# Performance work log

Hardware: AMD Instinct MI355X
Metric: run time of the kernel (lower is better)

## Reference

```python
"""Hybrid conditioned decoder trunk: 4 pre-norm residual layers over all SEQ positions.

Even layers: GLA (chunked gated linear attention) || sliding-window GQA with attention sinks.
Odd layers: differential attention || HGRN2 gated linear recurrence with state expansion.
Each mixer layer is followed by a gated ConvFFN (causal depthwise conv, width 3).
Every sub-layer is adaLN-modulated (shift, scale, gate) by a per-sequence vector c.
Inputs: x (BATCH, SEQ, D_MODEL) f32, c (BATCH, D_MODEL) f32, positions (BATCH, SEQ) int32, weights.
Output: (BATCH, SEQ, D_MODEL).
"""
import math
import jax, jax.numpy as jnp
from jax import lax
import numpy as np

D_MODEL = 1024
BATCH = 8
SEQ = 4096
DEPTH = 4

MIX_HALF = D_MODEL // 2
HEAD_DIM = 64
ROT_DIMS = HEAD_DIM // 4
ROPE_THETA = 500000.0
GLA_DK = 64
GLA_DV = 128
N_GLA_HEADS = MIX_HALF // GLA_DV
GLA_GATE_RANK = 16
GLA_GATE_NORMALIZER = 16.0
GLA_CHUNK = 64
N_SWA_HEADS = MIX_HALF // HEAD_DIM
N_SWA_KV_HEADS = 2
WINDOW = 128
N_DIFF_HEADS = MIX_HALF // (2 * HEAD_DIM)
Q_BLOCK = 128
HGRN_EXPAND = 128
N_HGRN_HEADS = MIX_HALF // HGRN_EXPAND
HGRN_DV = MIX_HALF // N_HGRN_HEADS
HGRN_CHUNK = 64
D_FF = 2816
CONV_WIDTH = 3
N_EVEN = (DEPTH + 1) // 2
N_ODD = DEPTH // 2
EVEN_SPLITS = (N_GLA_HEADS * GLA_DK, N_GLA_HEADS * GLA_DK, N_GLA_HEADS * GLA_DV, N_GLA_HEADS * GLA_DV,
               GLA_GATE_RANK, N_SWA_HEADS * HEAD_DIM, N_SWA_KV_HEADS * HEAD_DIM, N_SWA_KV_HEADS * HEAD_DIM)
ODD_SPLITS = (N_DIFF_HEADS * 2 * HEAD_DIM, N_DIFF_HEADS * 2 * HEAD_DIM, N_DIFF_HEADS * 2 * HEAD_DIM,
              N_HGRN_HEADS * HGRN_EXPAND, N_HGRN_HEADS * HGRN_EXPAND, N_HGRN_HEADS * HGRN_DV, N_HGRN_HEADS * HGRN_DV)


F32 = jnp.float32


def rms_norm(x, w, eps=1e-6):
    x32 = x.astype(F32)
    y = x32 * lax.rsqrt(jnp.mean(x32 * x32, axis=-1, keepdims=True) + eps)
    return (y * w.astype(F32)).astype(x.dtype)


def split_cols(t, sizes):
    idx = np.cumsum(np.array(sizes))[:-1].tolist()
    return jnp.split(t, idx, axis=-1)


def rope_tables(positions):
    inv_freq = ROPE_THETA ** (-jnp.arange(0, ROT_DIMS, 2, dtype=F32) / ROT_DIMS)
    ang = positions.astype(F32)[..., None] * inv_freq
    return jnp.cos(ang), jnp.sin(ang)


def apply_partial_rope(x, cos, sin):
    half = ROT_DIMS // 2
    shape = cos.shape[:2] + (1,) * (x.ndim - 3) + (half,)
    cs = cos.reshape(shape).astype(x.dtype)
    sn = sin.reshape(shape).astype(x.dtype)
    x1 = x[..., :half]
    x2 = x[..., half:ROT_DIMS]
    return jnp.concatenate([x1 * cs - x2 * sn, x2 * cs + x1 * sn, x[..., ROT_DIMS:]], axis=-1)


def gated_linear_chunked(q, k, v, log_g, chunk):
    """S_t = diag(exp(log_g_t)) S_{t-1} + k_t^T v_t ; o_t = q_t S_t (causal, inclusive).
    q, k, log_g: (B, S, H, dk); v: (B, S, H, dv) -> (B, S, H, dv). Chunkwise: exact
    intra-chunk pairwise decays plus an inter-chunk state carried over chunks."""
    bsz, seq, nh, dk = q.shape
    dv = v.shape[-1]
    n = seq // chunk

    def to_chunks(t):
        return t.reshape(bsz, n, chunk, nh, t.shape[-1]).transpose(1, 0, 3, 2, 4)

    qc, kc, vc = to_chunks(q), to_chunks(k), to_chunks(v)
    gc = to_chunks(log_g.astype(F32))
    causal = jnp.tril(jnp.ones((chunk, chunk), dtype=bool))[:, :, None]

    def step(state, inp):
        qb, kb, vb, gb = inp
        qb, kb, vb = qb.astype(F32), kb.astype(F32), vb.astype(F32)
        bcum = lax.cumsum(gb, axis=2)
        diff = bcum[:, :, :, None, :] - bcum[:, :, None, :, :]
        decay = jnp.exp(jnp.where(causal, diff, -jnp.inf))
        scores = jnp.einsum('bhik,bhjk,bhijk->bhij', qb, kb, decay)
        intra = jnp.einsum('bhij,bhjv->bhiv', scores, vb)
        inter = jnp.einsum('bhik,bhkv->bhiv', qb * jnp.exp(bcum), state)
        total = bcum[:, :, -1, :]
        state = state * jnp.exp(total)[..., None] + jnp.einsum(
            'bhjk,bhjv->bhkv', kb * jnp.exp(total[:, :, None, :] - bcum), vb)
        return state, intra + inter

    state0 = jnp.zeros((bsz, nh, dk, dv), F32)
    _, out = lax.scan(step, state0, (qc, kc, vc, gc))
    return out.transpose(1, 0, 3, 2, 4).reshape(bsz, seq, nh, dv).astype(v.dtype)


def sliding_window_sink_attention(q, k, v, sinks):
    """Causal sliding-window GQA (window WINDOW) with a learned sink logit per head,
    computed in banded blocks: each query block sees its own and the previous key block.
    q: (B, S, Hq, d); k, v: (B, S, Hkv, d); sinks: (Hq,)."""
    bsz, seq, hq, d = q.shape
    hkv = k.shape[2]
    grp = hq // hkv
    nb = seq // WINDOW
    qb = q.reshape(bsz, nb, WINDOW, hkv, grp, d)

    def with_prev(t):
        tb = t.reshape(bsz, nb, WINDOW, hkv, d)
        prev = jnp.concatenate([jnp.zeros_like(tb[:, :1]), tb[:, :-1]], axis=1)
        return jnp.concatenate([prev, tb], axis=2)

    kk, vv = with_prev(k), with_prev(v)
    s = jnp.einsum('bnqhgd,bnkhd->bnhgqk', qb, kk).astype(F32) * (d ** -0.5)
    qi = jnp.arange(WINDOW)[:, None] + WINDOW
    kj = jnp.arange(2 * WINDOW)[None, :]
    rel = qi - kj
    band = (rel >= 0) & (rel < WINDOW)
    blk = jnp.arange(nb)[:, None, None]
    mask = band[None] & ((blk > 0) | (kj >= WINDOW)[None])
    s = jnp.where(mask[None, :, None, None], s, -jnp.inf)
    sink = sinks.astype(F32).reshape(1, 1, hkv, grp, 1, 1)
    m = jnp.maximum(jnp.max(s, axis=-1, keepdims=True), sink)
    p = jnp.exp(s - m)
    p = p / (jnp.sum(p, axis=-1, keepdims=True) + jnp.exp(sink - m))
    o = jnp.einsum('bnhgqk,bnkhd->bnqhgd', p.astype(v.dtype), vv)
    return o.reshape(bsz, seq, hq, d)


def differential_attention(q, k, v, lam):
    """(softmax(q1 k1^T) - lam * softmax(q2 k2^T)) v, causal, swept over 128-query blocks.
    q, k: (B, S, H, 2, d); v: (B, S, H, 2d); lam: scalar f32."""
    bsz, seq, nh, _, d = q.shape
    nb = seq // Q_BLOCK
    qblocks = q.reshape(bsz, nb, Q_BLOCK, nh, 2, d).transpose(1, 0, 2, 3, 4, 5)
    kpos = jnp.arange(seq)
    scale = d ** -0.5

    def one_block(args):
        qb, n = args
        s = jnp.einsum('bqhmd,bkhmd->bhmqk', qb, k).astype(F32) * scale
        qpos = n * Q_BLOCK + jnp.arange(Q_BLOCK)
        s = jnp.where(kpos[None, :] <= qpos[:, None], s, -jnp.inf)
        p = jax.nn.softmax(s, axis=-1)
        a = p[:, :, 0] - lam * p[:, :, 1]
        return jnp.einsum('bhqk,bkhe->bqhe', a.astype(v.dtype), v)

    out = lax.map(one_block, (qblocks, jnp.arange(nb)))
    return out.transpose(1, 0, 2, 3, 4).reshape(bsz, seq, nh, v.shape[-1])


def even_mixer(h, w_in, gla_gate_w, gla_gate_b, gla_norm_w, swa_sinks, w_out, cos, sin):
    bsz, seq, _ = h.shape
    gq, gk, gv, gr, glr, sq, sk, sv = split_cols(h @ w_in, EVEN_SPLITS)
    gq = gq.reshape(bsz, seq, N_GLA_HEADS, GLA_DK) * (GLA_DK ** -0.5)
    gk = gk.reshape(bsz, seq, N_GLA_HEADS, GLA_DK)
    gv = gv.reshape(bsz, seq, N_GLA_HEADS, GLA_DV)
    log_a = jax.nn.log_sigmoid((glr @ gla_gate_w + gla_gate_b).astype(F32)) / GLA_GATE_NORMALIZER
    log_a = log_a.reshape(bsz, seq, N_GLA_HEADS, GLA_DK)
    o_gla = gated_linear_chunked(gq, gk, gv, log_a, GLA_CHUNK)
    o_gla = rms_norm(o_gla, gla_norm_w).reshape(bsz, seq, -1) * jax.nn.silu(gr)
    sq = apply_partial_rope(sq.reshape(bsz, seq, N_SWA_HEADS, HEAD_DIM), cos, sin)
    sk = apply_partial_rope(sk.reshape(bsz, seq, N_SWA_KV_HEADS, HEAD_DIM), cos, sin)
    sv = sv.reshape(bsz, seq, N_SWA_KV_HEADS, HEAD_DIM)
    o_swa = sliding_window_sink_attention(sq, sk, sv, swa_sinks).reshape(bsz, seq, -1)
    return jnp.concatenate([o_gla, o_swa], axis=-1) @ w_out


def odd_mixer(h, w_in, diff_lambda, diff_norm_w, lb, hgrn_norm_w, w_out, cos, sin, lam_init):
    bsz, seq, _ = h.shape
    dq, dk, dv, hq, hf, hi, hg = split_cols(h @ w_in, ODD_SPLITS)
    dq = apply_partial_rope(dq.reshape(bsz, seq, N_DIFF_HEADS, 2, HEAD_DIM), cos, sin)
    dk = apply_partial_rope(dk.reshape(bsz, seq, N_DIFF_HEADS, 2, HEAD_DIM), cos, sin)
    dv = dv.reshape(bsz, seq, N_DIFF_HEADS, 2 * HEAD_DIM)
    lv = diff_lambda.astype(F32)
    lam = jnp.exp(jnp.sum(lv[0] * lv[1])) - jnp.exp(jnp.sum(lv[2] * lv[3])) + lam_init
    o_diff = differential_attention(dq, dk, dv, lam)
    o_diff = rms_norm(o_diff, diff_norm_w).reshape(bsz, seq, -1) * (1.0 - lam_init)
    hq = (jax.nn.silu(hq) * (HGRN_EXPAND ** -0.5)).reshape(bsz, seq, N_HGRN_HEADS, HGRN_EXPAND)
    z = hf.astype(F32)
    log_f = jnp.logaddexp(jnp.log(lb), jnp.log1p(-lb) + jax.nn.log_sigmoid(z))
    k_in = (1.0 - lb) * jax.nn.sigmoid(-z)
    log_f = log_f.reshape(bsz, seq, N_HGRN_HEADS, HGRN_EXPAND)
    k_in = k_in.reshape(bsz, seq, N_HGRN_HEADS, HGRN_EXPAND)
    hi = hi.reshape(bsz, seq, N_HGRN_HEADS, HGRN_DV)
    o_h = gated_linear_chunked(hq, k_in, hi, log_f, HGRN_CHUNK)
    o_h = rms_norm(o_h, hgrn_norm_w).reshape(bsz, seq, -1) * jax.nn.silu(hg)
    return jnp.concatenate([o_diff, o_h], axis=-1) @ w_out


def conv_ffn(h, w_in, conv_w, conv_b, w_out):
    a, u = jnp.split(h @ w_in, 2, axis=-1)
    ap = jnp.pad(a, ((0, 0), (CONV_WIDTH - 1, 0), (0, 0)))
    a = ap[:, :-2] * conv_w[0] + ap[:, 1:-1] * conv_w[1] + ap[:, 2:] * conv_w[2] + conv_b
    return (jax.nn.silu(a) * u) @ w_out


def setup_inputs(seed: int = 0) -> dict:
    key = jax.random.key(seed)
    ks = jax.random.split(key, 32)

    def nrm(k, shape, s):
        return jax.random.normal(k, shape, F32) * s

    offsets = jax.random.randint(ks[2], (BATCH, 1), 0, 4096, dtype=jnp.int32)
    return {
        'x': nrm(ks[0], (BATCH, SEQ, D_MODEL), 1.0),
        'c': nrm(ks[1], (BATCH, D_MODEL), 1.0),
        'positions': offsets + jnp.arange(SEQ, dtype=jnp.int32)[None, :],
        'mod_w': nrm(ks[3], (DEPTH, D_MODEL, 6 * D_MODEL), 0.5 * D_MODEL ** -0.5),
        'mod_b': nrm(ks[4], (DEPTH, 6 * D_MODEL), 0.01),
        'norm_mix_w': 1.0 + nrm(ks[5], (DEPTH, D_MODEL), 0.02),
        'norm_ffn_w': 1.0 + nrm(ks[6], (DEPTH, D_MODEL), 0.02),
        'ev_w_in': nrm(ks[7], (N_EVEN, D_MODEL, sum(EVEN_SPLITS)), D_MODEL ** -0.5),
        'gla_gate_w': nrm(ks[8], (N_EVEN, GLA_GATE_RANK, N_GLA_HEADS * GLA_DK), GLA_GATE_RANK ** -0.5),
        'gla_gate_b': nrm(ks[9], (N_EVEN, N_GLA_HEADS * GLA_DK), 0.01),
        'gla_norm_w': 1.0 + nrm(ks[10], (N_EVEN, GLA_DV), 0.02),
        'swa_sinks': nrm(ks[11], (N_EVEN, N_SWA_HEADS), 1.0),
        'ev_w_out': nrm(ks[12], (N_EVEN, D_MODEL, D_MODEL), D_MODEL ** -0.5),
        'od_w_in': nrm(ks[13], (N_ODD, D_MODEL, sum(ODD_SPLITS)), D_MODEL ** -0.5),
        'diff_lambda': nrm(ks[14], (N_ODD, 4, HEAD_DIM), 0.1),
        'diff_norm_w': 1.0 + nrm(ks[15], (N_ODD, 2 * HEAD_DIM), 0.02),
        'hgrn_lb_logits': nrm(ks[16], (N_ODD, N_HGRN_HEADS * HGRN_EXPAND), 1.0),
        'hgrn_norm_w': 1.0 + nrm(ks[17], (N_ODD, HGRN_DV), 0.02),
        'od_w_out': nrm(ks[18], (N_ODD, D_MODEL, D_MODEL), D_MODEL ** -0.5),
        'ffn_w_in': nrm(ks[19], (DEPTH, D_MODEL, 2 * D_FF), D_MODEL ** -0.5),
        'ffn_conv_w': nrm(ks[20], (DEPTH, CONV_WIDTH, D_FF), CONV_WIDTH ** -0.5),
        'ffn_conv_b': nrm(ks[21], (DEPTH, D_FF), 0.01),
        'ffn_w_out': nrm(ks[22], (DEPTH, D_FF, D_MODEL), D_FF ** -0.5),
        'final_norm_w': 1.0 + nrm(ks[23], (D_MODEL,), 0.02),
    }


def reference(x, c, positions, mod_w, mod_b, norm_mix_w, norm_ffn_w, ev_w_in, gla_gate_w, gla_gate_b,
              gla_norm_w, swa_sinks, ev_w_out, od_w_in, diff_lambda, diff_norm_w, hgrn_lb_logits,
              hgrn_norm_w, od_w_out, ffn_w_in, ffn_conv_w, ffn_conv_b, ffn_w_out, final_norm_w):
    cos, sin = rope_tables(positions)
    lbs = lax.cumsum(jax.nn.softmax(hgrn_lb_logits.astype(F32), axis=0), axis=0)
    lbs = lbs - lbs[0:1]
    c_act = jax.nn.silu(c)
    for l in range(DEPTH):
        mod = (c_act @ mod_w[l] + mod_b[l])[:, None, :]
        sh1, sc1, g1, sh2, sc2, g2 = jnp.split(mod, 6, axis=-1)
        h = rms_norm(x, norm_mix_w[l]) * (1.0 + sc1) + sh1
        j = l // 2
        if l % 2 == 0:
            y = even_mixer(h, ev_w_in[j], gla_gate_w[j], gla_gate_b[j], gla_norm_w[j], swa_sinks[j],
                           ev_w_out[j], cos, sin)
        else:
            lam_init = 0.8 - 0.6 * math.exp(-0.3 * l)
            y = odd_mixer(h, od_w_in[j], diff_lambda[j], diff_norm_w[j], lbs[j], hgrn_norm_w[j],
                          od_w_out[j], cos, sin, lam_init)
        x = x + g1 * y
        h = rms_norm(x, norm_ffn_w[l]) * (1.0 + sc2) + sh2
        x = x + g2 * conv_ffn(h, ffn_w_in[l], ffn_conv_w[l], ffn_conv_b[l], ffn_w_out[l])
    return rms_norm(x, final_norm_w)
```

## Files before the change

### kernel.hip

```cpp
#include <hip/hip_runtime.h>
#include <hip/hip_cooperative_groups.h>
#include <hip/hip_bf16.h>
#include <cstdio>
#include <cstdint>
#include <cmath>
__device__ __forceinline__ int otid_() { int t = threadIdx.x; asm volatile("" : "+v"(t)); return t; }
namespace pg8 {
#define PG8_LAS __attribute__((address_space(3)))
typedef unsigned short bf16_t;
typedef short bf16x8 __attribute__((ext_vector_type(8)));
typedef float f32x4 __attribute__((ext_vector_type(4)));
typedef unsigned u32x4 __attribute__((ext_vector_type(4)));
constexpr int BM = 256, BK = 64, HALF = 128, HTB = HALF * BK * 2  , STAGE_BYTES = 8 * HTB, NXCD = 8, WGM = 8;

__host__ __device__ __forceinline__ int lds_byte(int r, int c) { const int st = (r >> 4) * 2 + (c >> 5), rr = r & 15, cc = c & 31, ob = rr * 64 + cc * 2; return st * 1024 + (ob ^ (((ob >> 9) & 1) << 5)); }
__host__ __device__ __forceinline__ void stage_rc(int b, int& R, int& C) { const int st = b / 1024, sb = b % 1024, swz = sb ^ (((sb >> 9) & 1) << 5); R = (st >> 1) * 16 + swz / 64; C = (st & 1) * 32 + (swz % 64) / 2; }
__host__ __device__ __forceinline__ int perm32(int rho) { const int n = rho >> 4, i = rho & 15; return 8 * (i >> 2) + 4 * n + (i & 3); }

struct Unit { int pm, pn; };
struct Gemm { const bf16_t* A; const bf16_t* Bt; int M, N, K; };

struct StaticOrder {
    int nM, nN, nwg, G, c;
    __host__ __device__ void init(int M, int N, int G_, int c_) { nM = M / BM; nN = N / BM; nwg = nM * nN; G = G_; c = c_; }
    __host__ __device__ bool next(int i, Unit& u) const {
        const long L = (long)i * G + c; if (L >= nwg) return false;
        int wgid = (int)L; { const int q = nwg / NXCD, r = nwg % NXCD, xcd = wgid % NXCD, off = wgid / NXCD; wgid = (xcd < r ? xcd * (q + 1) : r * (q + 1) + (xcd - r) * q) + off; }
        const int nig = WGM * nN, gid = wgid / nig, fm = gid * WGM, gsz = (nM - fm) < WGM ? (nM - fm) : WGM;
        u.pm = fm + ((wgid % nig) % gsz); u.pn = (wgid % nig) / gsz; return true;
    }
    __device__ __forceinline__ void a_ready(const Unit&) const {}
    __device__ __forceinline__ void done(const Unit&) const {}
};

__device__ __forceinline__ unsigned cvt_pk_bf16(float lo, float hi) { unsigned r; asm volatile("v_cvt_pk_bf16_f32 %0, %1, %2" : "=v"(r) : "v"(lo), "v"(hi)); return r; }
typedef float f32x2 __attribute__((ext_vector_type(2)));
template <class Epi, class Sched, bool ALIGN_EPI = false, bool SP2 = false>
__device__ __forceinline__ void gemm_phase(PG8_LAS unsigned char* lds, const Gemm g, const Sched& S, const Epi& E) {
    const int tid = otid_(), wid = __builtin_amdgcn_readfirstlane(tid >> 6), lane = tid & 63, wr = wid >> 2, wc = wid & 3, fr = lane & 15, fq = lane >> 4;
    const int K = g.K, nt = K / BK;
    unsigned voffA[2], voffB[2];
#pragma unroll
    for (int i = 0; i < 2; ++i) { int R, C; stage_rc(tid * 16 + i * 8192, R, C); const int Rb = Epi::PERM ? ((R & ~31) + perm32(R & 31)) : R;
        voffA[i] = (unsigned)(R * K + C) * 2u; voffB[i] = (unsigned)(Rb * K + C) * 2u; }
    const size_t kstep = (size_t)(BK * 2);
    const size_t hstep = (size_t)HALF * K * 2;
    const size_t tstep = 2 * hstep;
    const unsigned ldsw = (unsigned)wid * 1024u;
    const int aoff = lds_byte(wr * 64 + fr, fq * 8), boff = lds_byte(wc * 32 + fr, fq * 8);
#define PG8_SA(b, h) (((b) * 2 + (h)) * HTB)
#define PG8_SB(b, h) ((4 + (b) * 2 + (h)) * HTB)
#define PG8_STAGE(bufoff, gbase, voff) do { _Pragma("unroll") for (int _i = 0; _i < 2; ++_i) \
        __builtin_amdgcn_global_load_lds((const unsigned*)((const char*)(gbase) + (voff)[_i]), (PG8_LAS unsigned*)(lds + (bufoff) + ldsw + _i * 8192), 16, 0, 0); } while (0)
#define PG8_LDA(dst, b, h) do { _Pragma("unroll") for (int m = 0; m < 4; ++m) _Pragma("unroll") for (int k = 0; k < 2; ++k) dst[m][k] = *(const PG8_LAS bf16x8*)(lds + PG8_SA(b, h) + aoff + m * 2048 + k * 1024); } while (0)
#define PG8_LDB(dst, b, h) do { _Pragma("unroll") for (int n = 0; n < 2; ++n) _Pragma("unroll") for (int k = 0; k < 2; ++k) dst[n][k] = *(const PG8_LAS bf16x8*)(lds + PG8_SB(b, h) + boff + n * 2048 + k * 1024); } while (0)
#define PG8_MMA(ai, bj, At, Bt) do { __builtin_amdgcn_s_setprio(1); _Pragma("unroll") for (int m = 0; m < 4; ++m) _Pragma("unroll") for (int n = 0; n < 2; ++n) _Pragma("unroll") for (int k = 0; k < 2; ++k) \
        acc[ai][bj][m][n] = __builtin_amdgcn_mfma_f32_16x16x32_bf16(Bt[n][k], At[m][k], acc[ai][bj][m][n], 0, 0, 0); __builtin_amdgcn_s_setprio(0); } while (0)
#define PG8_WAIT_V(n) asm volatile("s_waitcnt vmcnt(" #n ")" ::: "memory")
#define PG8_WAIT_L(n) asm volatile("s_waitcnt lgkmcnt(" #n ")" ::: "memory")
#define PG8_BAR __builtin_amdgcn_s_barrier()
#define PG8_SCHED __builtin_amdgcn_sched_barrier(0)
    Unit cur, nxt; int ui = 0;
    if (!S.next(0, cur)) return;
    f32x4 acc[2][2][4][2];
#pragma unroll
    for (int a = 0; a < 2; ++a)
#pragma unroll
        for (int b = 0; b < 2; ++b)
#pragma unroll
            for (int m = 0; m < 4; ++m)
#pragma unroll
                for (int n = 0; n < 2; ++n) acc[a][b][m][n] = (f32x4){0.f, 0.f, 0.f, 0.f};
    bf16x8 At[4][2], B0[2][2], B1[2][2];
    const char* cA = (const char*)g.A + (size_t)cur.pm * tstep; const char* cB = (const char*)g.Bt + (size_t)cur.pn * tstep;
    S.a_ready(cur);
    if constexpr (SP2) {
        PG8_STAGE(PG8_SB(0, 0), cB, voffB); PG8_STAGE(PG8_SB(0, 1), cB + hstep, voffB); PG8_STAGE(PG8_SA(0, 0), cA, voffA); PG8_STAGE(PG8_SA(0, 1), cA + hstep, voffA);
        if (wr == 1) PG8_BAR;
        PG8_WAIT_V(2); PG8_BAR;
        PG8_STAGE(PG8_SB(1, 0), cB + kstep, voffB); PG8_STAGE(PG8_SA(1, 0), cA + kstep, voffA); PG8_STAGE(PG8_SB(1, 1), cB + hstep + kstep, voffB);
        PG8_WAIT_V(6); PG8_BAR;
    } else {
        PG8_STAGE(PG8_SB(0, 0), cB, voffB); PG8_STAGE(PG8_SA(0, 0), cA, voffA); PG8_STAGE(PG8_SB(0, 1), cB + hstep, voffB); PG8_STAGE(PG8_SA(0, 1), cA + hstep, voffA);
        if (wr == 1) PG8_BAR;
        PG8_WAIT_V(4); PG8_BAR;
        PG8_STAGE(PG8_SB(1, 0), cB + kstep, voffB); PG8_STAGE(PG8_SA(1, 0), cA + kstep, voffA); PG8_STAGE(PG8_SB(1, 1), cB + hstep + kstep, voffB);
        PG8_WAIT_V(6); PG8_BAR;
    }
    for (;;) {
        const bool has_next = S.next(ui + 1, nxt);
        const char* nA = has_next ? (const char*)g.A + (size_t)nxt.pm * tstep : cA; const char* nB = has_next ? (const char*)g.Bt + (size_t)nxt.pn * tstep : cB;
        for (int t = 0; t < nt; t += 2) {
            const bool last = (t == nt - 2);
            const char* a1 = cA + (size_t)(t + 1) * kstep;
            const char* a2 = last ? nA : cA + (size_t)(t + 2) * kstep; const char* b2 = last ? nB : cB + (size_t)(t + 2) * kstep;
            const char* a3 = a2 + kstep; const char* b3 = b2 + kstep;
            if (last && has_next) S.a_ready(nxt);
            if constexpr (SP2) {
            PG8_LDB(B0, 0, 0); PG8_LDB(B1, 0, 1); PG8_SCHED; PG8_LDA(At, 0, 0); PG8_STAGE(PG8_SA(1, 1), a1 + hstep, voffA);
            PG8_WAIT_V(8); PG8_WAIT_L(0); PG8_BAR; PG8_MMA(0, 0, At, B0); PG8_MMA(0, 1, At, B1); PG8_BAR; PG8_SCHED;
            PG8_LDA(At, 0, 1); PG8_STAGE(PG8_SB(0, 0), b2, voffB); PG8_STAGE(PG8_SB(0, 1), b2 + hstep, voffB); PG8_STAGE(PG8_SA(0, 0), a2, voffA);
            PG8_WAIT_V(8); PG8_WAIT_L(0); PG8_BAR; PG8_MMA(1, 0, At, B0); PG8_MMA(1, 1, At, B1); PG8_BAR; PG8_SCHED;
            PG8_LDB(B0, 1, 0); PG8_LDB(B1, 1, 1); PG8_SCHED; PG8_LDA(At, 1, 0); PG8_STAGE(PG8_SA(0, 1), a2 + hstep, voffA);
            PG8_WAIT_V(8); PG8_WAIT_L(0); PG8_BAR; PG8_MMA(0, 0, At, B0); PG8_MMA(0, 1, At, B1); PG8_BAR; PG8_SCHED;
            PG8_LDA(At, 1, 1); PG8_STAGE(PG8_SB(1, 0), b3, voffB); PG8_STAGE(PG8_SB(1, 1), b3 + hstep, voffB); PG8_STAGE(PG8_SA(1, 0), a3, voffA);
            PG8_WAIT_V(8); PG8_WAIT_L(0); PG8_BAR; PG8_MMA(1, 0, At, B0); PG8_MMA(1, 1, At, B1); PG8_BAR; PG8_SCHED;
            } else {
            PG8_LDB(B0, 0, 0); PG8_SCHED; PG8_LDA(At, 0, 0); PG8_STAGE(PG8_SA(1, 1), a1 + hstep, voffA);
            PG8_WAIT_L(8); PG8_BAR; PG8_WAIT_L(0); PG8_MMA(0, 0, At, B0); PG8_BAR; PG8_SCHED;
            PG8_LDB(B1, 0, 1); PG8_STAGE(PG8_SB(0, 0), b2, voffB);
            PG8_BAR; PG8_WAIT_L(0); PG8_MMA(0, 1, At, B1); PG8_BAR;
            PG8_LDA(At, 0, 1); PG8_STAGE(PG8_SA(0, 0), a2, voffA);
            PG8_BAR; PG8_WAIT_L(0); PG8_MMA(1, 0, At, B0); PG8_BAR; PG8_SCHED;
            PG8_STAGE(PG8_SB(0, 1), b2 + hstep, voffB);
            PG8_WAIT_V(6); PG8_BAR; PG8_MMA(1, 1, At, B1); PG8_BAR;
            PG8_LDB(B0, 1, 0); PG8_SCHED; PG8_LDA(At, 1, 0); PG8_STAGE(PG8_SA(0, 1), a2 + hstep, voffA);
            PG8_WAIT_L(8); PG8_BAR; PG8_WAIT_L(0); PG8_MMA(0, 0, At, B0); PG8_BAR; PG8_SCHED;
            PG8_LDB(B1, 1, 1); PG8_STAGE(PG8_SB(1, 0), b3, voffB);
            PG8_BAR; PG8_WAIT_L(0); PG8_MMA(0, 1, At, B1); PG8_BAR;
            PG8_LDA(At, 1, 1); PG8_STAGE(PG8_SA(1, 0), a3, voffA);
            PG8_BAR; PG8_WAIT_L(0); PG8_MMA(1, 0, At, B0); PG8_BAR; PG8_SCHED;
            PG8_STAGE(PG8_SB(1, 1), b3 + hstep, voffB);
            PG8_WAIT_V(6); PG8_BAR; PG8_MMA(1, 1, At, B1); PG8_BAR;
            }
        }
        if constexpr (ALIGN_EPI) { if (wr == 0) PG8_BAR; }
        if constexpr (!Epi::AFTER_DRAIN) { E(acc, cur, wr, wc, fr, fq); S.done(cur); }
        if (!has_next) break;
#pragma unroll
        for (int a = 0; a < 2; ++a)
#pragma unroll
            for (int b = 0; b < 2; ++b)
#pragma unroll
                for (int m = 0; m < 4; ++m)
#pragma unroll
                    for (int n = 0; n < 2; ++n) acc[a][b][m][n] = (f32x4){0.f, 0.f, 0.f, 0.f};
        cur = nxt; cA = nA; cB = nB; ++ui;
        if constexpr (ALIGN_EPI) { if (wr == 1) PG8_BAR; }
    }
    PG8_WAIT_V(0);
    if constexpr (!ALIGN_EPI) { if (wr == 0) PG8_BAR; }
    PG8_BAR;
    if constexpr (Epi::AFTER_DRAIN) { E.fused(acc, cur, wr, wc, fr, fq, lds, wid, lane); S.done(cur); }
#undef PG8_SA
#undef PG8_SB
#undef PG8_STAGE
#undef PG8_LDA
#undef PG8_LDB
#undef PG8_MMA
#undef PG8_WAIT_V
#undef PG8_WAIT_L
#undef PG8_BAR
#undef PG8_SCHED
}
}
#include <hip/hip_bf16.h>
namespace attn_body {
using bf16=__hip_bfloat16;
using bf16x8=__attribute__((ext_vector_type(8)))short;
using s16x4=__attribute__((ext_vector_type(4)))short;
using f32x16=__attribute__((ext_vector_type(16)))float;
using u32x4=__attribute__((ext_vector_type(4)))unsigned;
constexpr int BATCH=8,NHEAD=16,SEQ=4096,D=64,PITI=3584,PITO=1024;
constexpr int NW=8,QBLK=32,QB=QBLK*NW,KVBLK=64,NQB=SEQ/QB;
__device__ __forceinline__ int crow(int r,int hi){return (r&3)+8*(r>>2)+4*hi;}
#define SBAR() __builtin_amdgcn_sched_barrier(0)
__device__ __forceinline__ void cmask(f32x16&p0,f32x16&p1,int jb,int qrel,int hi){
  const float NEG=-INFINITY; int kb=64*jb+4*hi;
  #pragma unroll
  for(int r=0;r<16;++r){int kv=kb+(r&3)+8*(r>>2); if(kv>qrel)p0[r]=NEG; if(kv+32>qrel)p1[r]=NEG;}
}

constexpr int NSLOT=3, SLOTB=8192;
constexpr int LDS_K=0, LDS_V=NSLOT*SLOTB, LDS_WS=2*NSLOT*SLOTB, LDS_OST=LDS_WS+NW*64*4, LDS_BYTES=LDS_OST+NW*4096;
constexpr float C2=0.125f*1.4426950408889634f;
__device__ __forceinline__ void glds16(const void*gsrc,unsigned lds_dst){unsigned keep;
  asm volatile("s_mov_b32 %0, m0\n\ts_mov_b32 m0, %2\n\ts_nop 0\n\tglobal_load_lds_dwordx4 %1, off\n\ts_mov_b32 m0, %0":"=&s"(keep):"v"(gsrc),"s"(lds_dst):"memory");}
__device__ __forceinline__ float max3f(float a,float b,float c){float r;asm("v_max3_f32 %0, %1, %2, %3":"=v"(r):"v"(a),"v"(b),"v"(c));return r;}
__device__ __forceinline__ float max2f(float a,float b){float r;asm("v_max_f32_e32 %0, %1, %2":"=v"(r):"v"(a),"v"(b));return r;}
__device__ __forceinline__ float fadd_s(float a,float b){float r;asm("v_add_f32_e32 %0, %1, %2":"=v"(r):"v"(a),"v"(b));return r;}
__device__ __forceinline__ float fsub_s(float a,float b){float r;asm("v_sub_f32_e32 %0, %1, %2":"=v"(r):"v"(a),"v"(b));return r;}
typedef float f32x2_t __attribute__((ext_vector_type(2))); typedef __bf16 bf16x2_t __attribute__((ext_vector_type(2)));
__device__ __forceinline__ unsigned cvtpk_s(float lo,float hi){f32x2_t v={lo,hi};bf16x2_t b=__builtin_convertvector(v,bf16x2_t);return __builtin_bit_cast(unsigned,b);}
#define WAIT_BAR(N) asm volatile("s_waitcnt vmcnt(" #N ") lgkmcnt(0)\n\ts_barrier":::"memory")

__device__ __forceinline__ void qkt(f32x16&p0,f32x16&p1,const char*Kslot,const bf16x8*qr,const f32x16&negm,int r32,int hi){
  const char*kb=Kslot+hi*1024+r32*16;
  #pragma unroll
  for(int d0=0;d0<4;++d0){
    const bf16x8 b0=*reinterpret_cast<const bf16x8*>(kb+d0*2048);
    const bf16x8 b1=*reinterpret_cast<const bf16x8*>(kb+d0*2048+512);
    if(d0==0){p0=__builtin_amdgcn_mfma_f32_32x32x16_bf16(b0,qr[0],negm,0,0,0);p1=__builtin_amdgcn_mfma_f32_32x32x16_bf16(b1,qr[0],negm,0,0,0);}
    else{p0=__builtin_amdgcn_mfma_f32_32x32x16_bf16(b0,qr[d0],p0,0,0,0);p1=__builtin_amdgcn_mfma_f32_32x32x16_bf16(b1,qr[d0],p1,0,0,0);}}
}
typedef __attribute__((address_space(3))) const char* lds_cptr;
typedef short v4i16_t __attribute__((ext_vector_type(4)));
__device__ __forceinline__ void kload8(bf16x8*kf,lds_cptr kp){
  kf[0]=*(const __attribute__((address_space(3))) bf16x8*)(kp);      kf[1]=*(const __attribute__((address_space(3))) bf16x8*)(kp+512);
  kf[2]=*(const __attribute__((address_space(3))) bf16x8*)(kp+2048); kf[3]=*(const __attribute__((address_space(3))) bf16x8*)(kp+2560);
  kf[4]=*(const __attribute__((address_space(3))) bf16x8*)(kp+4096); kf[5]=*(const __attribute__((address_space(3))) bf16x8*)(kp+4608);
  kf[6]=*(const __attribute__((address_space(3))) bf16x8*)(kp+6144); kf[7]=*(const __attribute__((address_space(3))) bf16x8*)(kp+6656);
}
__device__ __forceinline__ void kload2(bf16x8*kf,lds_cptr kp,int j){ kf[2*j]=*(const __attribute__((address_space(3))) bf16x8*)(kp+j*2048); kf[2*j+1]=*(const __attribute__((address_space(3))) bf16x8*)(kp+j*2048+512); }
__device__ __forceinline__ s16x4 vtr(lds_cptr p){ return __builtin_bit_cast(s16x4,__builtin_amdgcn_ds_read_tr16_b64_v4i16((__attribute__((address_space(3))) v4i16_t*)p)); }
__device__ __forceinline__ float rowmax(const f32x16&p0,const f32x16&p1){
  float a=max3f(p0[0],p0[1],p1[0]),b=max3f(p0[2],p0[3],p1[1]);a=max3f(a,p1[2],p1[3]);
  #pragma unroll
  for(int r=4;r<16;r+=4){a=max3f(a,p0[r],p0[r+1]);b=max3f(b,p0[r+2],p0[r+3]);a=max3f(a,p1[r],p1[r+1]);b=max3f(b,p1[r+2],p1[r+3]);}
  const float m=max2f(a,b);
  auto rr=__builtin_amdgcn_permlane32_swap(__float_as_uint(m),__float_as_uint(m),false,false);
  return max2f(__uint_as_float(rr[0]),__uint_as_float(rr[1]));
}
__device__ __forceinline__ void pv(f32x16*o,int vb,bf16x8 pa0,bf16x8 pa1,bf16x8 pa2,bf16x8 pa3){
  #pragma unroll
  for(int d0=0;d0<2;++d0){s16x4 lo[4],hi[4];
    #pragma unroll
    for(int ks=0;ks<4;++ks){
      asm volatile("ds_read_b64_tr_b16 %0,%1 offset:%c2":"=&v"(lo[ks]):"v"(vb),"i"(d0*4096+ks*1024):"memory");
      asm volatile("ds_read_b64_tr_b16 %0,%1 offset:%c2":"=&v"(hi[ks]):"v"(vb),"i"(d0*4096+ks*1024+512):"memory");}
    asm volatile("s_waitcnt lgkmcnt(0)":::"memory");SBAR();
    #define PK(k) (bf16x8){lo[k][0],lo[k][1],lo[k][2],lo[k][3],hi[k][0],hi[k][1],hi[k][2],hi[k][3]}
    o[d0]=__builtin_amdgcn_mfma_f32_32x32x16_bf16(pa0,PK(0),o[d0],0,0,0);
    o[d0]=__builtin_amdgcn_mfma_f32_32x32x16_bf16(pa1,PK(1),o[d0],0,0,0);
    o[d0]=__builtin_amdgcn_mfma_f32_32x32x16_bf16(pa2,PK(2),o[d0],0,0,0);
    o[d0]=__builtin_amdgcn_mfma_f32_32x32x16_bf16(pa3,PK(3),o[d0],0,0,0);
    #undef PK
  }
}

#ifndef ATTN_STORE16
#define ATTN_STORE16(p,v) (*(u32x4*)(p)=(v))
#endif
template<int THRL> __device__ __forceinline__ void attn_unit(int b,int h,int qb,const bf16*Q,const bf16*__restrict__ K,const bf16*__restrict__ V,bf16*O,char*shm){
  const int tid=otid_(),lane=tid&63,r32=lane&31,hi=lane>>5; const int wid=__builtin_amdgcn_readfirstlane(tid>>6);
  const long rowbase=(long)b*SEQ; const int q0=qb*QB;
  const bf16*Qw=Q+(rowbase+q0+wid*QBLK)*PITI;
  const bf16*Kh=K+rowbase*PITI,*Vh=V+rowbase*PITI;
  const unsigned lds0=(unsigned)(uintptr_t)shm;
  float*wsf=(float*)(shm+LDS_WS)+wid*64;
  const bf16*ksrc=Kh+(long)lane*PITI+wid*8;
  const bf16*vsrc=Vh+(long)(16*(wid&3)+(lane>>2))*PITI+(wid>>2)*32+(lane&3)*8;
  const unsigned kdst=lds0+LDS_K+wid*1024, vdst=lds0+LDS_V+wid*1024;
  #define DMA_K(t,slot) glds16(ksrc+(long)(t)*KVBLK*PITI,(unsigned)__builtin_amdgcn_readfirstlane(kdst+(slot)))
  #define DMA_V(t,slot) glds16(vsrc+(long)(t)*KVBLK*PITI,(unsigned)__builtin_amdgcn_readfirstlane(vdst+(slot)))
  const int vb0=(int)(lds0+LDS_V)+((lane>>4)&1)*32+(lane&3)*8+(4*hi+((lane&15)>>2))*64;
  const char*Kbase=shm+LDS_K; bf16x8 kf[8];
  const lds_cptr shm3=(lds_cptr)shm; const lds_cptr kp0=shm3+LDS_K+hi*1024+r32*16; const lds_cptr vp0=shm3+LDS_V+((lane>>4)&1)*32+(lane&3)*8+(4*hi+((lane&15)>>2))*64;
  const int NT=(q0+QB)/KVBLK;
  DMA_K(0,0);DMA_V(0,0);DMA_K(1,SLOTB);
  bf16x8 qr[4];
  #pragma unroll
  for(int d0=0;d0<4;++d0)qr[d0]=*reinterpret_cast<const bf16x8*>(&Qw[(long)r32*PITI+d0*16+hi*8]);
  float mhat=0.f,l_reg=0.f;f32x16 o[2];o[0]=f32x16{};o[1]=f32x16{};f32x16 negm=f32x16{};asm volatile("":"+v"(negm));
  const int qrel=wid*QBLK+r32;
  #define CMASK(P0,P1,t) do{int jb_=(t)-(NT-4); if(jb_>=0)cmask(P0,P1,jb_,qrel,hi);}while(0)
  bool resc=false;
  #define START(P0,P1) do{ const float rm=rowmax(P0,P1); resc=false; \
    { const float dl=rm; mhat=fadd_s(mhat,dl); \
      _Pragma("unroll") for(int r=0;r<16;++r){P0[r]=fsub_s(P0[r],dl);P1[r]=fsub_s(P1[r],dl);} \
      _Pragma("unroll") for(int r=0;r<16;++r)negm[r]=-mhat; asm volatile("":"+v"(negm)); } \
    _Pragma("unroll") for(int r=0;r<16;++r)P0[r]=__builtin_amdgcn_exp2f(P0[r]); }while(0)
  #define RESC() do{ if(resc){ asm volatile("s_waitcnt lgkmcnt(0)":::"memory"); \
      _Pragma("unroll") for(int d_=0;d_<2;++d_) _Pragma("unroll") for(int r=0;r<16;++r)o[d_][r]*=wsf[crow(r,hi)]; } }while(0)
  f32x16 pA0,pA1,pB0,pB1;
  int sl_prev=0,sl_cur=0,sl_next=SLOTB;
  #define ROT() do{sl_prev=sl_cur;sl_cur=sl_next;sl_next=(sl_next==(NSLOT-1)*SLOTB)?0:sl_next+SLOTB;}while(0)
  DMA_K(2,2*SLOTB);
  WAIT_BAR(3);
  qkt(pA0,pA1,Kbase,qr,negm,r32,hi);asm volatile("s_nop 15\n\ts_nop 7":"+v"(pA0),"+v"(pA1));CMASK(pA0,pA1,0);
  START(pA0,pA1);
  _Pragma("unroll") for(int r=0;r<16;++r)pA1[r]=__builtin_amdgcn_exp2f(pA1[r]);
  WAIT_BAR(0);
  DMA_K(3,0);DMA_V(1,SLOTB);
  ROT();
  kload8(kf,kp0+sl_cur);
  WAIT_BAR(2);
  s16x4 vlo[8],vhi[8]; u32x4 pw0,pw1,pw2,pw3;
  #define PKW(P,B) cvtpk_s(P[B],P[B+1])
  #define PAF(k) __builtin_bit_cast(bf16x8,pw##k)
  #define VFR(i) (bf16x8){vlo[i][0],vlo[i][1],vlo[i][2],vlo[i][3],vhi[i][0],vhi[i][1],vhi[i][2],vhi[i][3]}
  #define PIN(x) asm volatile("":"+v"(x))
  #define MX3(a,b,c) __builtin_fmaxf(__builtin_fmaxf((a),(b)),(c))
  #define GAPA(MF,A0,A1,A2,A3,W0,W1,PW) do{ MF; sacc+=A0; sacc+=A1; sacc+=A2; sacc+=A3; PIN(sacc); W0; W1; PIN(PW); SBAR(); }while(0)
  #define EX(v) __builtin_amdgcn_exp2f(v)
  #define GAPB(MF,X,B) do{ MF; X[B]=EX(X[B]); X[B+1]=EX(X[B+1]); X[B+2]=EX(X[B+2]); X[B+3]=EX(X[B+3]); PIN(X); SBAR(); }while(0)
  #define VRD(i) do{ vlo[i]=vtr(vp_+(((i)>>2)*4096+((i)&3)*1024)); vhi[i]=vtr(vp_+(((i)>>2)*4096+((i)&3)*1024+512)); }while(0)
  #define KRD(G,j) do{ if(G){ kload2(kf,kp0+sl_next,j); SBAR(); } }while(0)
  #define STEP(C0,C1,P0,P1,t,GK,GV,GL) do{ SBAR(); \
    const lds_cptr vp_=vp0+sl_prev; \
    VRD(0); SBAR(); float sacc=(P0[0]+P0[1]); \
    GAPA(C0=__builtin_amdgcn_mfma_f32_32x32x16_bf16(kf[0],qr[0],negm,0,0,0), P0[2],P0[3],P0[4],P0[5],     pw0[0]=PKW(P0,0), pw0[1]=PKW(P0,2), pw0); \
    VRD(4); SBAR(); GAPA(C1=__builtin_amdgcn_mfma_f32_32x32x16_bf16(kf[1],qr[0],negm,0,0,0), P0[6],P0[7],P0[8],P0[9],     pw0[2]=PKW(P0,4), pw0[3]=PKW(P0,6), pw0); \
    VRD(1); SBAR(); GAPA(C0=__builtin_amdgcn_mfma_f32_32x32x16_bf16(kf[2],qr[1],C0,0,0,0),   P0[10],P0[11],P0[12],P0[13], pw1[0]=PKW(P0,8), pw1[1]=PKW(P0,10), pw1); \
    VRD(5); SBAR(); GAPA(C1=__builtin_amdgcn_mfma_f32_32x32x16_bf16(kf[3],qr[1],C1,0,0,0),   P0[14],P0[15],P1[0],P1[1],   pw1[2]=PKW(P0,12),pw1[3]=PKW(P0,14), pw1); \
    VRD(2); SBAR(); GAPA(C0=__builtin_amdgcn_mfma_f32_32x32x16_bf16(kf[4],qr[2],C0,0,0,0),   P1[2],P1[3],P1[4],P1[5],     pw2[0]=PKW(P1,0), pw2[1]=PKW(P1,2), pw2); \
    VRD(6); SBAR(); GAPA(C1=__builtin_amdgcn_mfma_f32_32x32x16_bf16(kf[5],qr[2],C1,0,0,0),   P1[6],P1[7],P1[8],P1[9],     pw2[2]=PKW(P1,4), pw2[3]=PKW(P1,6), pw2); \
    VRD(3); SBAR(); GAPA(C0=__builtin_amdgcn_mfma_f32_32x32x16_bf16(kf[6],qr[3],C0,0,0,0),   P1[10],P1[11],P1[12],P1[13], pw3[0]=PKW(P1,8), pw3[1]=PKW(P1,10), pw3); \
    VRD(7); SBAR(); GAPA(C1=__builtin_amdgcn_mfma_f32_32x32x16_bf16(kf[7],qr[3],C1,0,0,0),   P1[14],P1[15],0.f,0.f,       pw3[2]=PKW(P1,12),pw3[3]=PKW(P1,14), pw3); \
    l_reg+=sacc; \
    if(GK){DMA_K((t)+3,sl_cur);} if(GV){DMA_V((t)+1,sl_next);} \
    CMASK(C0,C1,t); \
    { float a=MX3(C0[0],C0[1],C1[0]),b=MX3(C0[2],C0[3],C1[1]); a=MX3(a,C1[2],C1[3]); \
      _Pragma("unroll") for(int r=4;r<16;r+=4){a=MX3(a,C0[r],C0[r+1]);b=MX3(b,C0[r+2],C0[r+3]);a=MX3(a,C1[r],C1[r+1]);b=MX3(b,C1[r+2],C1[r+3]);} \
      float rm=__builtin_fmaxf(a,b); { auto rr=__builtin_amdgcn_permlane32_swap(__float_as_uint(rm),__float_as_uint(rm),false,false); rm=__builtin_fmaxf(__uint_as_float(rr[0]),__uint_as_float(rr[1])); } \
      resc=false; \
      if(__builtin_expect(__any(rm>(float)THRL),0)){ const float dl=__builtin_fmaxf(rm,0.f); mhat+=dl; \
        _Pragma("unroll") for(int r=0;r<16;++r){C0[r]-=dl;C1[r]-=dl;} \
        _Pragma("unroll") for(int r=0;r<16;++r)negm[r]=-mhat; asm volatile("":"+v"(negm)); \
        const float f=__builtin_amdgcn_exp2f(-dl); l_reg*=f; if(hi==0)wsf[r32]=f; resc=true; } } \
    SBAR(); \
    GAPB(o[0]=__builtin_amdgcn_mfma_f32_32x32x16_bf16(PAF(0),VFR(0),o[0],0,0,0), C0,0); \
    GAPB(o[1]=__builtin_amdgcn_mfma_f32_32x32x16_bf16(PAF(0),VFR(4),o[1],0,0,0), C0,4); \
    KRD(GL,0); GAPB(o[0]=__builtin_amdgcn_mfma_f32_32x32x16_bf16(PAF(1),VFR(1),o[0],0,0,0), C0,8); \
    KRD(GL,1); GAPB(o[1]=__builtin_amdgcn_mfma_f32_32x32x16_bf16(PAF(1),VFR(5),o[1],0,0,0), C0,12); \
    KRD(GL,2); GAPB(o[0]=__builtin_amdgcn_mfma_f32_32x32x16_bf16(PAF(2),VFR(2),o[0],0,0,0), C1,0); \
    KRD(GL,3); GAPB(o[1]=__builtin_amdgcn_mfma_f32_32x32x16_bf16(PAF(2),VFR(6),o[1],0,0,0), C1,4); \
    GAPB(o[0]=__builtin_amdgcn_mfma_f32_32x32x16_bf16(PAF(3),VFR(3),o[0],0,0,0), C1,8); \
    GAPB(o[1]=__builtin_amdgcn_mfma_f32_32x32x16_bf16(PAF(3),VFR(7),o[1],0,0,0), C1,12); \
    }while(0)
  int t=1;
  #undef CMASK
  #define CMASK(P0,P1,t) do{}while(0)
  for(;t+5<NT;t+=2){
    STEP(pB0,pB1,pA0,pA1,t,true,true,true);     WAIT_BAR(2); RESC(); ROT();
    STEP(pA0,pA1,pB0,pB1,t+1,true,true,true);   WAIT_BAR(2); RESC(); ROT();
  }
  #undef CMASK
  #define CMASK(P0,P1,t) do{int jb_=(t)-(NT-4); if(jb_>=0)cmask(P0,P1,jb_,qrel,hi);}while(0)
  #define ENDW(tt) do{ if((tt)+3<NT){WAIT_BAR(2);} else if((tt)+2<NT){WAIT_BAR(1);} else {WAIT_BAR(0);} }while(0)
  for(;t+1<NT;t+=2){
    STEP(pB0,pB1,pA0,pA1,t,(t+3<NT),(t+1<NT),(t+1<NT));       ENDW(t);   RESC(); ROT();
    STEP(pA0,pA1,pB0,pB1,t+1,(t+4<NT),(t+2<NT),(t+2<NT));     ENDW(t+1); RESC(); ROT();
  }
  STEP(pB0,pB1,pA0,pA1,NT-1,false,false,false); RESC();
  { float sacc=pB0[0]+pB0[1]; _Pragma("unroll") for(int r=2;r<16;++r)sacc+=pB0[r]; _Pragma("unroll") for(int r=0;r<16;++r)sacc+=pB1[r]; l_reg+=sacc;
    pw0=(u32x4){PKW(pB0,0),PKW(pB0,2),PKW(pB0,4),PKW(pB0,6)};pw1=(u32x4){PKW(pB0,8),PKW(pB0,10),PKW(pB0,12),PKW(pB0,14)};pw2=(u32x4){PKW(pB1,0),PKW(pB1,2),PKW(pB1,4),PKW(pB1,6)};pw3=(u32x4){PKW(pB1,8),PKW(pB1,10),PKW(pB1,12),PKW(pB1,14)};
    SBAR(); pv(o,vb0+sl_cur,PAF(0),PAF(1),PAF(2),PAF(3)); }
  #undef PKW
  #undef PAF
  #undef VFR
  #undef PIN
  #undef MX3
  #undef GAPA
  #undef GAPB
  #undef EX
  #undef VRD
  #undef KRD
  #undef STEP
  #undef ENDW
  {auto rr=__builtin_amdgcn_permlane32_swap(__float_as_uint(l_reg),__float_as_uint(l_reg),false,false);l_reg=__uint_as_float(rr[0])+__uint_as_float(rr[1]);}
  if(hi==0)wsf[32+r32]=l_reg;asm volatile("s_waitcnt lgkmcnt(0)":::"memory");
  float rli[16];
  #pragma unroll
  for(int r=0;r<16;++r)rli[r]=__builtin_amdgcn_rcpf(wsf[32+crow(r,hi)]);
  bf16*Ow=O+(rowbase+q0+wid*QBLK)*PITO;
  { bf16*stg=(bf16*)(shm+LDS_OST)+wid*2048;
    #pragma unroll
    for(int r=0;r<16;++r){const int orow=crow(r,hi);
      #pragma unroll
      for(int d0=0;d0<2;++d0)stg[orow*64+d0*32+r32]=__float2bfloat16(o[d0][r]*rli[r]);}
    asm volatile("s_waitcnt lgkmcnt(0)":::"memory");
    #pragma unroll
    for(int i=0;i<4;++i){const int row=i*8+(lane>>3),ch=lane&7; const u32x4 v=*(const u32x4*)(stg+row*64+ch*8); ATTN_STORE16(Ow+(long)row*PITO+ch*8,v);} }
  asm volatile("s_waitcnt lgkmcnt(0)\n\ts_barrier":::"memory");
  #undef DMA_K
  #undef DMA_V
  #undef CMASK
  #undef START
  #undef RESC
  #undef ROT
}
constexpr int ATTN_LDS_BYTES=LDS_BYTES;
#undef SBAR
#undef WAIT_BAR
}

namespace cg = cooperative_groups;
typedef unsigned short bf16_t;
typedef float f32x4 __attribute__((ext_vector_type(4)));
typedef float f32x16 __attribute__((ext_vector_type(16)));
typedef unsigned u32x4 __attribute__((ext_vector_type(4)));
typedef unsigned u32x2 __attribute__((ext_vector_type(2)));
typedef short bf16x8 __attribute__((ext_vector_type(8)));
#define LAS3 __attribute__((address_space(3)))

constexpr int T_ = 32768, DM_ = 1024, SEQ_ = 4096, DFF_ = 2816;
constexpr int NTHR = 512;
constexpr int LDS_BYTES = 147456;
constexpr size_t MiB_ = 1u << 20;
constexpr size_t WS_MOD = 0, WS_COS = 1 * MiB_, WS_SIN = 2 * MiB_, WS_BAR = 3 * MiB_;
constexpr size_t WS_WIN = 4 * MiB_, WS_WOUT = 11 * MiB_, WS_FIN = 13 * MiB_, WS_FOUT = 24 * MiB_;
constexpr size_t WS_A = 32 * MiB_, WS_X2 = 96 * MiB_, WS_ST = 160 * MiB_, WS_TOT = 224 * MiB_, WS_R1 = 226 * MiB_, WS_END = 450 * MiB_;
constexpr size_t WS_HP = WS_ST, WS_HU = WS_ST + 12 * MiB_, WS_HA = WS_ST + 24 * MiB_;
constexpr float LOG2E_ = 1.4426950408889634f;
constexpr float QSCALE_ = 0.125f * 1.4426950408889634f;

struct Params {
    const float* x; const float* c; const int* positions; const float* mod_w; const float* mod_b; const float* norm_mix_w; const float* norm_ffn_w;
    const float* ev_w_in; const float* gla_gate_w; const float* gla_gate_b; const float* gla_norm_w; const float* swa_sinks; const float* ev_w_out;
    const float* od_w_in; const float* diff_lambda; const float* diff_norm_w; const float* hgrn_lb_logits; const float* hgrn_norm_w; const float* od_w_out;
    const float* ffn_w_in; const float* ffn_conv_w; const float* ffn_conv_b; const float* ffn_w_out; const float* final_norm_w;
    float* out; unsigned char* ws; unsigned long long pad[6];
};

__device__ __forceinline__ unsigned pk2(float lo, float hi) {
    typedef float f32x2_t __attribute__((ext_vector_type(2))); typedef __bf16 bf16x2_t __attribute__((ext_vector_type(2)));
    f32x2_t v = {lo, hi}; bf16x2_t b = __builtin_convertvector(v, bf16x2_t); return __builtin_bit_cast(unsigned, b);
}
__device__ __forceinline__ float bflo(unsigned u) { return __uint_as_float(u << 16); }
__device__ __forceinline__ float bfhi(unsigned u) { return __uint_as_float(u & 0xffff0000u); }
__device__ __forceinline__ float sigmoidf_(float x) { return __builtin_amdgcn_rcpf(1.f + __expf(-x)); }
__device__ __forceinline__ float siluf_(float x) { return x * __builtin_amdgcn_rcpf(1.f + __expf(-x)); }
__device__ __forceinline__ float wave_sum(float v) {
#pragma unroll
    for (int o = 1; o < 64; o <<= 1) v += __shfl_xor(v, o);
    return v;
}
__device__ __forceinline__ int crow_(int r, int hi) { return (r & 3) + 8 * (r >> 2) + 4 * hi; }

namespace pg8 {
struct EpiProj {
    static constexpr bool PERM = true, AFTER_DRAIN = false;
    bf16_t* O; int ldc; unsigned ropemask; unsigned scalemask; float scale; const float* cs; const float* sn;
    __device__ __forceinline__ void operator()(const f32x4 (&acc)[2][2][4][2], const Unit& u, int wr, int wc, int fr, int fq) const {
        const int row0 = u.pm * BM + wr * 64 + fr; const int col0 = u.pn * BM + wc * 32 + 8 * fq;
#pragma unroll
        for (int bj = 0; bj < 2; ++bj) {
            const int grp = u.pn * 2 + bj;
            const bool rope = ((ropemask >> grp) & 1u) && ((wc & 1) == 0);
            const float sc = ((scalemask >> grp) & 1u) ? scale : 1.f;
#pragma unroll
            for (int ai = 0; ai < 2; ++ai)
#pragma unroll
                for (int m = 0; m < 4; ++m) {
                    const int row = row0 + ai * HALF + m * 16;
                    f32x4 v0 = acc[ai][bj][m][0], v1 = acc[ai][bj][m][1];
                    if (rope) {
                        const f32x4 c0 = *(const f32x4*)(cs + (size_t)row * 8), c1 = *(const f32x4*)(cs + (size_t)row * 8 + 4);
                        const f32x4 s0 = *(const f32x4*)(sn + (size_t)row * 8), s1 = *(const f32x4*)(sn + (size_t)row * 8 + 4);
                        const float sg = (fq == 0) ? -1.f : 1.f;
#pragma unroll
                        for (int e = 0; e < 4; ++e) {
                            const float p0 = __shfl_xor(v0[e], 16), p1 = __shfl_xor(v1[e], 16);
                            const float r0 = v0[e] * c0[e] + sg * p0 * s0[e], r1 = v1[e] * c1[e] + sg * p1 * s1[e];
                            if (fq < 2) { v0[e] = r0; v1[e] = r1; }
                        }
                    }
                    v0 = v0 * sc; v1 = v1 * sc;
                    u32x4 w; w.x = pk2(v0[0], v0[1]); w.y = pk2(v0[2], v0[3]); w.z = pk2(v1[0], v1[1]); w.w = pk2(v1[2], v1[3]);
                    *(u32x4*)(O + (size_t)row * ldc + col0 + bj * HALF) = w;
                    asm volatile("" ::: "memory");
                }
        }
    }
};
struct EpiRes {
    static constexpr bool PERM = false, AFTER_DRAIN = false;
    const float* xin; float* xout; const float* gate;
    __device__ __forceinline__ void operator()(const f32x4 (&acc)[2][2][4][2], const Unit& u, int wr, int wc, int fr, int fq) const {
        const int col0 = u.pn * BM + wc * 32 + 4 * fq;
        const float* g = gate + (size_t)((u.pm * BM) >> 12) * 6144 + col0;
        f32x4 gv[2][2];
#pragma unroll
        for (int bj = 0; bj < 2; ++bj)
#pragma unroll
            for (int n = 0; n < 2; ++n) gv[bj][n] = *(const f32x4*)(g + bj * HALF + n * 16);
        const size_t off0 = (size_t)(u.pm * BM + wr * 64 + fr) * 1024 + col0;
        f32x4 xb[2][2][2];
#pragma unroll
        for (int bj = 0; bj < 2; ++bj)
#pragma unroll
            for (int n = 0; n < 2; ++n) xb[0][bj][n] = *(const f32x4*)(xin + off0 + bj * HALF + n * 16);
#pragma unroll
        for (int grp = 0; grp < 8; ++grp) {
            const int ai = grp >> 2, m = grp & 3;
            if (grp + 1 < 8) {
                const size_t offn = off0 + (size_t)(((grp + 1) >> 2) * HALF + ((grp + 1) & 3) * 16) * 1024;
#pragma unroll
                for (int bj = 0; bj < 2; ++bj)
#pragma unroll
                    for (int n = 0; n < 2; ++n) xb[(grp + 1) & 1][bj][n] = *(const f32x4*)(xin + offn + bj * HALF + n * 16);
            }
            const size_t off = off0 + (size_t)(ai * HALF + m * 16) * 1024;
#pragma unroll
            for (int bj = 0; bj < 2; ++bj)
#pragma unroll
                for (int n = 0; n < 2; ++n) *(f32x4*)(xout + off + bj * HALF + n * 16) = xb[grp & 1][bj][n] + gv[bj][n] * acc[ai][bj][m][n];
            asm volatile("" ::: "memory");
        }
    }
};
struct EpiFfn {
    static constexpr bool PERM = true, AFTER_DRAIN = false;
    bf16_t* G; float* HP; float* HU; float* HA; const float* cw; const float* cb;
    __device__ __forceinline__ void operator()(const f32x4 (&acc)[2][2][4][2], const Unit& u, int wr, int wc, int fr, int fq) const {
        const int ch0 = u.pn * 128 + wc * 32 + 8 * fq;
        f32x4 w0[2], w1[2], w2[2], bb[2];
#pragma unroll
        for (int n = 0; n < 2; ++n) { w0[n] = *(const f32x4*)(cw + ch0 + 4 * n); w1[n] = *(const f32x4*)(cw + DFF_ + ch0 + 4 * n); w2[n] = *(const f32x4*)(cw + 2 * DFF_ + ch0 + 4 * n); bb[n] = *(const f32x4*)(cb + ch0 + 4 * n); }
        const int lane = fr + 16 * fq;
        const int src1 = (lane & ~15) | ((fr + 15) & 15), src2 = (lane & ~15) | ((fr + 14) & 15);
#pragma unroll
        for (int ai = 0; ai < 2; ++ai) {
            const int seg = u.pm * 4 + ai * 2 + wr;
#pragma unroll
            for (int m = 0; m < 4; ++m) {
                const int row = u.pm * BM + ai * HALF + wr * 64 + m * 16 + fr;
                f32x4 val[2];
#pragma unroll
                for (int n = 0; n < 2; ++n) {
                    const f32x4 a = acc[ai][0][m][n];
                    f32x4 ap = (f32x4){0.f, 0.f, 0.f, 0.f};
                    if (m > 0) ap = acc[ai][0][m > 0 ? m - 1 : 0][n];
#pragma unroll
                    for (int e = 0; e < 4; ++e) {
                        const float t1 = (fr == 15) ? ap[e] : a[e];
                        const float t2 = (fr >= 14) ? ap[e] : a[e];
                        const float p1 = __shfl(t1, src1), p2 = __shfl(t2, src2);
                        val[n][e] = w2[n][e] * a[e] + w1[n][e] * p1 + w0[n][e] * p2 + bb[n][e];
                    }
                }
                const f32x4 u0 = acc[ai][1][m][0], u1 = acc[ai][1][m][1];
                f32x4 g0, g1;
#pragma unroll
                for (int e = 0; e < 4; ++e) { g0[e] = siluf_(val[0][e]) * u0[e]; g1[e] = siluf_(val[1][e]) * u1[e]; }
                u32x4 w; w.x = pk2(g0[0], g0[1]); w.y = pk2(g0[2], g0[3]); w.z = pk2(g1[0], g1[1]); w.w = pk2(g1[2], g1[3]);
                *(u32x4*)(G + (size_t)row * DFF_ + ch0) = w;
                if (m == 0 && fr < 2) {
                    const size_t ho = (size_t)(seg * 2 + fr) * DFF_ + ch0;
                    *(f32x4*)(HP + ho) = val[0]; *(f32x4*)(HP + ho + 4) = val[1];
                    *(f32x4*)(HU + ho) = u0; *(f32x4*)(HU + ho + 4) = u1;
                }
                if (m == 3 && fr >= 14) {
                    const size_t ho = (size_t)(seg * 2 + (fr - 14)) * DFF_ + ch0;
                    *(f32x4*)(HA + ho) = acc[ai][0][3][0]; *(f32x4*)(HA + ho + 4) = acc[ai][0][3][1];
                }
                asm volatile("" ::: "memory");
            }
        }
    }
};
}

struct Ctx { Params p; unsigned char* lds; int tid, lane, wave, gw, ngw; };

__device__ __forceinline__ void phase_prologue(const Ctx& C) {
    const Params& p = C.p;
    float* cact = (float*)C.lds;
    float* red = (float*)(C.lds + 32768);
    float* mod = (float*)(p.ws + WS_MOD);
    const int tid = C.tid;
    for (int i = tid; i < 8192; i += NTHR) { const float c = p.c[i]; cact[i] = c / (1.f + __expf(-c)); }
    __syncthreads();
    const int col = tid & 63, kp = tid >> 6;
    for (int g = blockIdx.x; g < 384; g += gridDim.x) {
        const int l = g / 96, j = (g % 96) * 64 + col;
        const float* w = p.mod_w + (size_t)l * 1024 * 6144 + (size_t)(kp * 128) * 6144 + j;
        float a0 = 0.f, a1 = 0.f, a2 = 0.f, a3 = 0.f, a4 = 0.f, a5 = 0.f, a6 = 0.f, a7 = 0.f;
        const float* ca = cact + kp * 128;
#pragma unroll 8
        for (int k = 0; k < 128; ++k) {
            const float wv = w[(size_t)k * 6144];
            a0 += ca[k] * wv; a1 += ca[1024 + k] * wv; a2 += ca[2048 + k] * wv; a3 += ca[3072 + k] * wv;
            a4 += ca[4096 + k] * wv; a5 += ca[5120 + k] * wv; a6 += ca[6144 + k] * wv; a7 += ca[7168 + k] * wv;
        }
        float* r = red + (kp * 8) * 64 + col;
        r[0] = a0; r[64] = a1; r[128] = a2; r[192] = a3; r[256] = a4; r[320] = a5; r[384] = a6; r[448] = a7;
        __syncthreads();
        { const int b = tid >> 6; float s = 0.f;
#pragma unroll
          for (int kk = 0; kk < 8; ++kk) s += red[(kk * 8 + b) * 64 + col];
          mod[(size_t)(l * 8 + b) * 6144 + j] = s + p.mod_b[l * 6144 + j]; }
        __syncthreads();
    }
    float* cs = (float*)(p.ws + WS_COS); float* sn = (float*)(p.ws + WS_SIN);
    const float invf[8] = {1.0f, 0.1939227432012558f, 0.03760603070259094f, 0.007292664609849453f, 0.0014142135623842478f, 0.00027424818836152554f, 5.3182957344688475e-05f, 1.0313385246263351e-05f};
    for (int r = blockIdx.x * NTHR + tid; r < T_; r += gridDim.x * NTHR) {
        const float pos = (float)p.positions[r];
        f32x4 c4[2], s4[2];
#pragma unroll
        for (int i = 0; i < 8; ++i) {
            const float ang = pos * invf[i];
            const double xr = (double)ang * 0.15915494309189535;
            const float f = (float)(xr - rint(xr));
            c4[i >> 2][i & 3] = __builtin_amdgcn_cosf(f); s4[i >> 2][i & 3] = __builtin_amdgcn_sinf(f);
        }
        *(f32x4*)(cs + (size_t)r * 8) = c4[0]; *(f32x4*)(cs + (size_t)r * 8 + 4) = c4[1];
        *(f32x4*)(sn + (size_t)r * 8) = s4[0]; *(f32x4*)(sn + (size_t)r * 8 + 4) = s4[1];
    }
}

__device__ __forceinline__ void tr_item(const float* W, int Nsrc, int srccol0, bf16_t* WT, int K, int dstrow0, int k0, float* scr, int lane) {
#pragma unroll 8
    for (int i = 0; i < 32; ++i) { const int kk = 2 * i + (lane >> 5); scr[kk * 33 + (lane & 31)] = W[(size_t)(k0 + kk) * Nsrc + srccol0 + (lane & 31)]; }
    asm volatile("s_waitcnt lgkmcnt(0)" ::: "memory");
    const int c = lane & 7;
#pragma unroll
    for (int j = 0; j < 4; ++j) { const int n = (lane >> 3) + 8 * j; const float* s = scr + (8 * c) * 33 + n;
        u32x4 o; o.x = pk2(s[0 * 33], s[1 * 33]); o.y = pk2(s[2 * 33], s[3 * 33]); o.z = pk2(s[4 * 33], s[5 * 33]); o.w = pk2(s[6 * 33], s[7 * 33]);
        *(u32x4*)(WT + (size_t)(dstrow0 + n) * K + k0 + 8 * c) = o; }
    asm volatile("s_waitcnt lgkmcnt(0)" ::: "memory");
}
__device__ __forceinline__ void phase_convert(const Ctx& C, int l) {
    const Params& p = C.p; const int j = l >> 1; const bool even = !(l & 1);
    float* scr = (float*)(C.lds + C.wave * 16384);
    bf16_t* WIN = (bf16_t*)(p.ws + WS_WIN); bf16_t* WOUT = (bf16_t*)(p.ws + WS_WOUT); bf16_t* FIN = (bf16_t*)(p.ws + WS_FIN); bf16_t* FOUT = (bf16_t*)(p.ws + WS_FOUT);
    const int nA = even ? 80 : 112;
    const int IA = 16 * nA, IB = 16 * 32, IC = 16 * 176, ID = 44 * 32;
    const float* win = even ? p.ev_w_in + (size_t)j * 1024 * 2320 : p.od_w_in + (size_t)j * 1024 * 3584;
    const float* wout = even ? p.ev_w_out + (size_t)j * 1024 * 1024 : p.od_w_out + (size_t)j * 1024 * 1024;
    const float* fin = p.ffn_w_in + (size_t)l * 1024 * 5632; const float* fout = p.ffn_w_out + (size_t)l * 2816 * 1024;
    for (int it = C.gw; it < IA + IB + IC + ID; it += C.ngw) {
        int r = it;
        if (r < IA) { const int kb = r / nA, nb = r % nA, n0 = nb * 32; int sc = n0;
            if (even) { if (n0 >= 512 && n0 < 768) continue; if (n0 >= 1792) sc = n0 - 240; else if (n0 >= 768) sc = n0 - 256; }
            tr_item(win, even ? 2320 : 3584, sc, WIN, 1024, n0, kb * 64, scr, C.lane); continue; }
        r -= IA;
        if (r < IB) { const int kb = r / 32, nb = r % 32; tr_item(wout, 1024, nb * 32, WOUT, 1024, nb * 32, kb * 64, scr, C.lane); continue; }
        r -= IB;
        if (r < IC) { const int kb = r / 176, nb = r % 176, n0 = nb * 32; const int pn = n0 >> 8, jj = n0 & 255;
            const int sc = (jj < 128) ? pn * 128 + jj : 2816 + pn * 128 + (jj - 128);
            tr_item(fin, 5632, sc, FIN, 1024, n0, kb * 64, scr, C.lane); continue; }
        r -= IC;
        { const int kb = r / 32, nb = r % 32; tr_item(fout, 1024, nb * 32, FOUT, 2816, nb * 32, kb * 64, scr, C.lane); }
    }
    if (even) {
        const float* gw = p.gla_gate_w + (size_t)j * 16 * 256;
        for (int u = blockIdx.x * NTHR + C.tid; u < 256 * 128; u += gridDim.x * NTHR) {
            const int k8 = u & 127, n = u >> 7;
            float g[16];
#pragma unroll
            for (int r = 0; r < 16; ++r) g[r] = gw[r * 256 + n];
            float o[8];
#pragma unroll
            for (int e = 0; e < 8; ++e) {
                const float* wr = win + (size_t)(k8 * 8 + e) * 2320 + 1536;
                const f32x4 a0 = *(const f32x4*)wr, a1 = *(const f32x4*)(wr + 4), a2 = *(const f32x4*)(wr + 8), a3 = *(const f32x4*)(wr + 12);
                o[e] = a0[0] * g[0] + a0[1] * g[1] + a0[2] * g[2] + a0[3] * g[3] + a1[0] * g[4] + a1[1] * g[5] + a1[2] * g[6] + a1[3] * g[7]
                     + a2[0] * g[8] + a2[1] * g[9] + a2[2] * g[10] + a2[3] * g[11] + a3[0] * g[12] + a3[1] * g[13] + a3[2] * g[14] + a3[3] * g[15];
            }
            u32x4 w; w.x = pk2(o[0], o[1]); w.y = pk2(o[2], o[3]); w.z = pk2(o[4], o[5]); w.w = pk2(o[6], o[7]);
            *(u32x4*)(WIN + (size_t)(512 + n) * 1024 + k8 * 8) = w;
        }
    }
}

__device__ __forceinline__ void phase_norm(const Ctx& C, const float* xin, const float* w, const float* modl, int shoff, int scoff, bf16_t* out) {
    for (int row = C.gw; row < T_; row += C.ngw) {
        const f32x4* xr = (const f32x4*)(xin + (size_t)row * 1024) + C.lane;
        f32x4 v[4]; float ss = 0.f;
#pragma unroll
        for (int j = 0; j < 4; ++j) { v[j] = xr[64 * j]; ss += (v[j].x * v[j].x + v[j].y * v[j].y) + (v[j].z * v[j].z + v[j].w * v[j].w); }
        const float rs = rsqrtf(wave_sum(ss) * (1.f / 1024.f) + 1e-6f);
        const float* mb = modl + (size_t)(row >> 12) * 6144;
        u32x2* o8 = (u32x2*)(out + (size_t)row * 1024) + C.lane;
#pragma unroll
        for (int j = 0; j < 4; ++j) {
            const int col = 4 * C.lane + 256 * j;
            const f32x4 w4 = *(const f32x4*)(w + col), sc = *(const f32x4*)(mb + scoff + col), sh = *(const f32x4*)(mb + shoff + col);
            const f32x4 y = (v[j] * rs) * w4 * (sc + 1.f) + sh;
            u32x2 q; q.x = pk2(y.x, y.y); q.y = pk2(y.z, y.w); o8[64 * j] = q;
        }
    }
}
__device__ __forceinline__ void phase_final_norm(const Ctx& C, float* x, const float* w) {
    for (int row = C.gw; row < T_; row += C.ngw) {
        f32x4* xr = (f32x4*)(x + (size_t)row * 1024) + C.lane;
        f32x4 v[4]; float ss = 0.f;
#pragma unroll
        for (int j = 0; j < 4; ++j) { v[j] = xr[64 * j]; ss += (v[j].x * v[j].x + v[j].y * v[j].y) + (v[j].z * v[j].z + v[j].w * v[j].w); }
        const float rs = rsqrtf(wave_sum(ss) * (1.f / 1024.f) + 1e-6f);
#pragma unroll
        for (int j = 0; j < 4; ++j) { const f32x4 w4 = *(const f32x4*)(w + 4 * C.lane + 256 * j); xr[64 * j] = (v[j] * rs) * w4; }
    }
}

__device__ __forceinline__ void phase_diff_combine(const Ctx& C, int l) {
    const Params& p = C.p; const int j = l >> 1;
    const float lam_init = 0.8f - 0.6f * expf(-0.3f * (float)l);
    const float* lv = p.diff_lambda + j * 256;
    const float s1 = wave_sum(lv[C.lane] * lv[64 + C.lane]), s2 = wave_sum(lv[128 + C.lane] * lv[192 + C.lane]);
    const float lam = expf(s1) - expf(s2) + lam_init;
    const bf16_t* X2 = (const bf16_t*)(p.ws + WS_X2); bf16_t* A = (bf16_t*)(p.ws + WS_A);
    const int head = C.lane >> 4, d0 = (C.lane & 15) * 8;
    const float* nw = p.diff_norm_w + j * 128 + d0;
    const f32x4 n0 = *(const f32x4*)nw, n1 = *(const f32x4*)(nw + 4);
    const float og = 1.f - lam_init;
    for (int row = C.gw; row < T_; row += C.ngw) {
        const bf16_t* src = X2 + (size_t)row * 1024 + head * 256 + d0;
        const u32x4 a = *(const u32x4*)src, b = *(const u32x4*)(src + 128);
        float od[8];
        od[0] = bflo(a.x) - lam * bflo(b.x); od[1] = bfhi(a.x) - lam * bfhi(b.x); od[2] = bflo(a.y) - lam * bflo(b.y); od[3] = bfhi(a.y) - lam * bfhi(b.y);
        od[4] = bflo(a.z) - lam * bflo(b.z); od[5] = bfhi(a.z) - lam * bfhi(b.z); od[6] = bflo(a.w) - lam * bflo(b.w); od[7] = bfhi(a.w) - lam * bfhi(b.w);
        float ss = 0.f;
#pragma unroll
        for (int e = 0; e < 8; ++e) ss += od[e] * od[e];
        ss += __shfl_xor(ss, 1); ss += __shfl_xor(ss, 2); ss += __shfl_xor(ss, 4); ss += __shfl_xor(ss, 8);
        const float rs = rsqrtf(ss * (1.f / 128.f) + 1e-6f) * og;
        u32x4 w; w.x = pk2(od[0] * rs * n0[0], od[1] * rs * n0[1]); w.y = pk2(od[2] * rs * n0[2], od[3] * rs * n0[3]);
        w.z = pk2(od[4] * rs * n1[0], od[5] * rs * n1[1]); w.w = pk2(od[6] * rs * n1[2], od[7] * rs * n1[3]);
        *(u32x4*)(A + (size_t)row * 1024 + head * 128 + d0) = w;
    }
}

__device__ __forceinline__ void phase_ffn_fixup(const Ctx& C, int l) {
    const Params& p = C.p;
    const float* HP = (const float*)(p.ws + WS_HP); const float* HU = (const float*)(p.ws + WS_HU); const float* HA = (const float*)(p.ws + WS_HA);
    bf16_t* G = (bf16_t*)(p.ws + WS_R1);
    const float* cw = p.ffn_conv_w + (size_t)l * 3 * DFF_;
    for (int u = blockIdx.x * NTHR + C.tid; u < 512 * 2 * 704; u += gridDim.x * NTHR) {
        const int c4 = u % 704, sj = u / 704, jj = sj & 1, seg = sj >> 1, ch = c4 * 4;
        const size_t ho = (size_t)sj * DFF_ + ch;
        f32x4 val = *(const f32x4*)(HP + ho); const f32x4 uu = *(const f32x4*)(HU + ho);
        if ((seg & 63) != 0) {
            const f32x4 am1 = *(const f32x4*)(HA + (size_t)((seg - 1) * 2 + 1) * DFF_ + ch), am2 = *(const f32x4*)(HA + (size_t)((seg - 1) * 2) * DFF_ + ch);
            const f32x4 w0 = *(const f32x4*)(cw + ch), w1 = *(const f32x4*)(cw + DFF_ + ch);
            if (jj == 0) val = val + w1 * am1 + w0 * am2; else val = val + w0 * am1;
        }
        u32x2 q; q.x = pk2(siluf_(val.x) * uu.x, siluf_(val.y) * uu.y); q.y = pk2(siluf_(val.z) * uu.z, siluf_(val.w) * uu.w);
        *(u32x2*)(G + (size_t)(seg * 64 + jj) * DFF_ + ch) = q;
    }
}

__device__ __forceinline__ void phase_swa(const Ctx& C, int l) {
    const Params& p = C.p;
    const bf16_t* proj = (const bf16_t*)(p.ws + WS_R1); bf16_t* A = (bf16_t*)(p.ws + WS_A);
    bf16_t* Ks = (bf16_t*)C.lds;
    bf16_t* Vt = (bf16_t*)(C.lds + 27648);
    const int tid = C.tid, lane = C.lane, wid = C.wave, r32 = lane & 31, hi = lane >> 5;
    const float* sinks = p.swa_sinks + (l >> 1) * 8;
    for (int u = blockIdx.x; u < 1024; u += gridDim.x) {
        const int b = u >> 7, kvh = (u >> 6) & 1, qb = u & 63, q0 = qb * 64; const size_t rowbase = (size_t)b * SEQ_;
        for (int c = tid; c < 1536; c += NTHR) {
            const int kk = c >> 3, ch = c & 7, pl = q0 - 128 + kk;
            u32x4 kv = (u32x4){0u, 0u, 0u, 0u}, vv = (u32x4){0u, 0u, 0u, 0u};
            if (pl >= 0) { const bf16_t* src = proj + (rowbase + pl) * 2560 + 2304 + kvh * 64 + ch * 8; kv = *(const u32x4*)src; vv = *(const u32x4*)(src + 128); }
            *(u32x4*)(Ks + kk * 72 + ch * 8) = kv;
            bf16_t* vd = Vt + (ch * 8) * 200 + kk;
            vd[0] = (bf16_t)(vv.x & 0xffffu); vd[200] = (bf16_t)(vv.x >> 16); vd[400] = (bf16_t)(vv.y & 0xffffu); vd[600] = (bf16_t)(vv.y >> 16);
            vd[800] = (bf16_t)(vv.z & 0xffffu); vd[1000] = (bf16_t)(vv.z >> 16); vd[1200] = (bf16_t)(vv.w & 0xffffu); vd[1400] = (bf16_t)(vv.w >> 16);
        }
        __syncthreads();
        const int g = wid >> 1, qh = kvh * 4 + g, qhalf = wid & 1, pq = q0 + 32 * qhalf + r32;
        const bf16_t* qsrc = proj + (rowbase + pq) * 2560 + 1792 + qh * 64;
        bf16x8 qr[4];
#pragma unroll
        for (int d0 = 0; d0 < 4; ++d0) qr[d0] = *(const bf16x8*)(qsrc + d0 * 16 + hi * 8);
        f32x16 s[5];
#pragma unroll
        for (int t = 0; t < 5; ++t) {
            f32x16 a = {};
#pragma unroll
            for (int d0 = 0; d0 < 4; ++d0) {
                const bf16x8 kf = *(const bf16x8*)(Ks + (32 * (qhalf + t) + r32) * 72 + d0 * 16 + hi * 8);
                a = __builtin_amdgcn_mfma_f32_32x32x16_bf16(kf, qr[d0], a, 0, 0, 0);
            }
            s[t] = a;
        }
        const float sink2 = sinks[qh] * LOG2E_;
        float mx = sink2;
#pragma unroll
        for (int t = 0; t < 5; ++t)
#pragma unroll
            for (int r = 0; r < 16; ++r) {
                const int pk = q0 - 128 + 32 * (qhalf + t) + crow_(r, hi);
                const bool valid = (pk >= 0) && (pk <= pq) && (pq - pk < 128);
                const float v = valid ? s[t][r] : -INFINITY; s[t][r] = v; mx = fmaxf(mx, v);
            }
        mx = fmaxf(mx, __shfl_xor(mx, 32));
        float sum = 0.f;
#pragma unroll
        for (int t = 0; t < 5; ++t)
#pragma unroll
            for (int r = 0; r < 16; ++r) { const float e = __builtin_amdgcn_exp2f(s[t][r] - mx); s[t][r] = e; sum += e; }
        sum += __shfl_xor(sum, 32);
        sum += __builtin_amdgcn_exp2f(sink2 - mx);
        const float inv = 1.f / sum;
        f32x16 o[2]; o[0] = f32x16{}; o[1] = f32x16{};
#pragma unroll
        for (int t = 0; t < 5; ++t)
#pragma unroll
            for (int ss = 0; ss < 2; ++ss) {
                u32x4 pw; pw.x = pk2(s[t][8 * ss + 0], s[t][8 * ss + 1]); pw.y = pk2(s[t][8 * ss + 2], s[t][8 * ss + 3]); pw.z = pk2(s[t][8 * ss + 4], s[t][8 * ss + 5]); pw.w = pk2(s[t][8 * ss + 6], s[t][8 * ss + 7]);
                const bf16x8 pf = __builtin_bit_cast(bf16x8, pw);
#pragma unroll
                for (int dt = 0; dt < 2; ++dt) {
                    const bf16_t* vp = Vt + (32 * dt + r32) * 200 + 32 * (qhalf + t) + 16 * ss + 4 * hi;
                    const u32x2 lo = *(const u32x2*)vp, h2 = *(const u32x2*)(vp + 8);
                    u32x4 vw; vw.x = lo.x; vw.y = lo.y; vw.z = h2.x; vw.w = h2.y;
                    o[dt] = __builtin_amdgcn_mfma_f32_32x32x16_bf16(__builtin_bit_cast(bf16x8, vw), pf, o[dt], 0, 0, 0);
                }
            }
        bf16_t* orow = A + (rowbase + pq) * 1024 + 512 + qh * 64;
#pragma unroll
        for (int dt = 0; dt < 2; ++dt)
#pragma unroll
            for (int g4 = 0; g4 < 4; ++g4) {
                u32x2 q; q.x = pk2(o[dt][4 * g4] * inv, o[dt][4 * g4 + 1] * inv); q.y = pk2(o[dt][4 * g4 + 2] * inv, o[dt][4 * g4 + 3] * inv);
                *(u32x2*)(orow + 32 * dt + 8 * g4 + 4 * hi) = q;
            }
        __syncthreads();
    }
}

template <int MODE> struct LaCfg {
    static constexpr int DK = MODE ? 128 : 64, LQ = DK + 8, LG = DK + 4, PITCH = MODE ? 3584 : 2560, NG = DK / 8;
    static constexpr int QCOL = MODE ? 1536 : 0, KCOL = MODE ? 0 : 256, ZCOL = MODE ? 2048 : 512, VCOL = MODE ? 2560 : 768, GCOL = MODE ? 3072 : 1280, OCOL = MODE ? 512 : 0;
    static constexpr int O_QB = 0, O_KB = O_QB + 64 * LQ * 2, O_GF = O_KB + 64 * LQ * 2, O_VT = O_GF + 64 * LG * 4, O_SC = O_VT + 128 * 72 * 2, O_QE = O_SC + 64 * 72 * 2,
                         O_KT = O_QE + 64 * LQ * 2  , O_SEG = O_KT + DK * 72 * 2, O_RED = O_SEG + 8 * 128 * 4, O_PAR = O_RED + 8 * 64 * 4, O_END = O_PAR + 128 * 4;
    static_assert(O_END <= LDS_BYTES, "LA LDS map");
};
__device__ __forceinline__ void unpack8(const u32x4 w, float (&f)[8]) { f[0] = bflo(w.x); f[1] = bfhi(w.x); f[2] = bflo(w.y); f[3] = bfhi(w.y); f[4] = bflo(w.z); f[5] = bfhi(w.z); f[6] = bflo(w.w); f[7] = bfhi(w.w); }
__device__ __forceinline__ u32x4 pack8(const float (&f)[8]) { u32x4 w; w.x = pk2(f[0], f[1]); w.y = pk2(f[2], f[3]); w.z = pk2(f[4], f[5]); w.w = pk2(f[6], f[7]); return w; }
__device__ __forceinline__ void ld8f(const float* p, float (&f)[8]) { const f32x4 a = *(const f32x4*)p, b = *(const f32x4*)(p + 4); f[0] = a[0]; f[1] = a[1]; f[2] = a[2]; f[3] = a[3]; f[4] = b[0]; f[5] = b[1]; f[6] = b[2]; f[7] = b[3]; }

template <int MODE> struct LaRaw { static constexpr int NI = 64 * LaCfg<MODE>::NG / NTHR; u32x4 z[NI], k[NI], q[NI], v[2]; };
template <int MODE, bool NEEDQ> __device__ __forceinline__ void la_fetch(const Ctx& C, int b, int h, int c, LaRaw<MODE>& R) {
    typedef LaCfg<MODE> Cf; const bf16_t* proj = (const bf16_t*)(C.p.ws + WS_R1);
    const size_t row0 = (size_t)b * SEQ_ + (size_t)c * 64;
#pragma unroll
    for (int it = 0; it < LaRaw<MODE>::NI; ++it) {
        const int u = C.tid + it * NTHR, r = u / Cf::NG, kk = (u % Cf::NG) * 8;
        const bf16_t* rp = proj + (row0 + r) * Cf::PITCH + h * Cf::DK + kk;
        R.z[it] = *(const u32x4*)(rp + Cf::ZCOL);
        if (MODE == 0) R.k[it] = *(const u32x4*)(rp + Cf::KCOL);
        if (NEEDQ) R.q[it] = *(const u32x4*)(rp + Cf::QCOL);
    }
#pragma unroll
    for (int it = 0; it < 2; ++it) {
        const int u = C.tid + it * NTHR, r = u >> 4, g8 = u & 15;
        R.v[it] = *(const u32x4*)(proj + (row0 + r) * Cf::PITCH + Cf::VCOL + h * 128 + g8 * 8);
    }
}
template <int MODE, bool NEEDQ> __device__ __forceinline__ void la_store(const Ctx& C, const LaRaw<MODE>& R, const float* par, bf16_t* Qb, bf16_t* Kb, float* Gf, bf16_t* Vt) {
    typedef LaCfg<MODE> Cf;
#pragma unroll
    for (int it = 0; it < LaRaw<MODE>::NI; ++it) {
        const int u = C.tid + it * NTHR, r = u / Cf::NG, kk = (u % Cf::NG) * 8;
        float z[8], kv[8], lg[8], pc[8];
        unpack8(R.z[it], z); ld8f(par + kk, pc);
        if (MODE == 0) {
            unpack8(R.k[it], kv);
#pragma unroll
            for (int e = 0; e < 8; ++e) { const float x = z[e] + pc[e]; lg[e] = (fminf(x, 0.f) * LOG2E_ - __log2f(1.f + __expf(-fabsf(x)))) * (1.f / 16.f); }
        } else {
#pragma unroll
            for (int e = 0; e < 8; ++e) {
                const float zz = fminf(fmaxf(z[e], -60.f), 60.f), ez = __expf(-zz), sg = __builtin_amdgcn_rcpf(1.f + ez), lb = pc[e];
                lg[e] = __log2f(lb + (1.f - lb) * sg); kv[e] = (1.f - lb) * (ez * sg);
            }
        }
        *(u32x4*)(Kb + r * Cf::LQ + kk) = pack8(kv);
        float* gd = Gf + r * Cf::LG + kk;
        *(f32x4*)gd = (f32x4){lg[0], lg[1], lg[2], lg[3]}; *(f32x4*)(gd + 4) = (f32x4){lg[4], lg[5], lg[6], lg[7]};
        if (NEEDQ) {
            float q[8]; unpack8(R.q[it], q);
#pragma unroll
            for (int e = 0; e < 8; ++e) q[e] = MODE ? siluf_(q[e]) * 0.08838834764831845f : q[e] * 0.125f;
            *(u32x4*)(Qb + r * Cf::LQ + kk) = pack8(q);
        }
    }
#pragma unroll
    for (int it = 0; it < 2; ++it) {
        const int u = C.tid + it * NTHR, r = u >> 4, g8 = u & 15;
        const u32x4 w = R.v[it];
        bf16_t* vd = Vt + (g8 * 8) * 72 + r;
        vd[0] = (bf16_t)(w.x & 0xffffu); vd[72] = (bf16_t)(w.x >> 16); vd[144] = (bf16_t)(w.y & 0xffffu); vd[216] = (bf16_t)(w.y >> 16);
        vd[288] = (bf16_t)(w.z & 0xffffu); vd[360] = (bf16_t)(w.z >> 16); vd[432] = (bf16_t)(w.w & 0xffffu); vd[504] = (bf16_t)(w.w >> 16);
    }
}
template <int MODE> __device__ __forceinline__ void la_params(const Ctx& C, int l, int h, float* par) {
    typedef LaCfg<MODE> Cf; const int j = l >> 1;
    if (C.tid < Cf::DK) {
        if (MODE == 0) par[C.tid] = C.p.gla_gate_b[j * 256 + h * 64 + C.tid];
        else { const float* lg0 = C.p.hgrn_lb_logits + h * 128 + C.tid; par[C.tid] = (j == 0) ? 0.f : sigmoidf_(lg0[512] - lg0[0]); }
    }
}
template <int MODE> __device__ __forceinline__ void la_cumsum(const Ctx& C, float* Gf, float* segs) {
    typedef LaCfg<MODE> Cf; constexpr int DK = Cf::DK, NSEG = NTHR / DK, RPS = 64 / NSEG;
    const int k = C.tid % DK, seg = C.tid / DK;
    float v[RPS];
#pragma unroll
    for (int i = 0; i < RPS; ++i) v[i] = Gf[(seg * RPS + i) * Cf::LG + k];
#pragma unroll
    for (int i = 1; i < RPS; ++i) v[i] += v[i - 1];
    segs[seg * DK + k] = v[RPS - 1];
    __syncthreads();
    float off = 0.f;
#pragma unroll
    for (int s = 0; s < NSEG; ++s) { const float t = segs[s * DK + k]; off += (s < seg) ? t : 0.f; }
#pragma unroll
    for (int i = 0; i < RPS; ++i) Gf[(seg * RPS + i) * Cf::LG + k] = v[i] + off;
}

template <int MODE> __device__ __forceinline__ void phase_la_p1(const Ctx& C, int l) {
    typedef LaCfg<MODE> Cf; const Params& p = C.p; constexpr int DK = Cf::DK, LQ = Cf::LQ, LG = Cf::LG, NG = Cf::NG;
    bf16_t* Kb = (bf16_t*)(C.lds + Cf::O_KB); float* Gf = (float*)(C.lds + Cf::O_GF); bf16_t* Vt = (bf16_t*)(C.lds + Cf::O_VT);
    bf16_t* KhT = (bf16_t*)(C.lds + Cf::O_KT); float* segs = (float*)(C.lds + Cf::O_SEG);
    bf16_t* ST = (bf16_t*)(p.ws + WS_ST); float* TOT = (float*)(p.ws + WS_TOT);
    const int r16 = C.lane & 15, g = C.lane >> 4, w = C.wave;
    float* par = (float*)(C.lds + Cf::O_PAR);
    LaRaw<MODE> R; int hcur = -1;
    if ((int)blockIdx.x < 2048) la_fetch<MODE, false>(C, (int)blockIdx.x >> 8, ((int)blockIdx.x >> 6) & 3, (int)blockIdx.x & 63, R);
    for (int it = blockIdx.x; it < 2048; it += gridDim.x) {
        const int bh = it >> 6, c = it & 63, b = bh >> 2, h = bh & 3;
        if (h != hcur) { la_params<MODE>(C, l, h, par); hcur = h; __syncthreads(); }
        la_store<MODE, false>(C, R, par, nullptr, Kb, Gf, Vt);
        { const int nx = it + (int)gridDim.x; if (nx < 2048) la_fetch<MODE, false>(C, nx >> 8, (nx >> 6) & 3, nx & 63, R); }
        __syncthreads();
        la_cumsum<MODE>(C, Gf, segs);
        __syncthreads();
        for (int u = C.tid; u < 64 * NG; u += NTHR) {
            const int r = u / NG, kk = (u % NG) * 8;
            float kv[8], gj[8], gt[8];
            unpack8(*(const u32x4*)(Kb + r * LQ + kk), kv); ld8f(Gf + r * LG + kk, gj); ld8f(Gf + 63 * LG + kk, gt);
            bf16_t* kd = KhT + kk * 72 + r;
#pragma unroll
            for (int e = 0; e < 8; e += 2) { const unsigned pw = pk2(kv[e] * __builtin_amdgcn_exp2f(gt[e] - gj[e]), kv[e + 1] * __builtin_amdgcn_exp2f(gt[e + 1] - gj[e + 1]));
                kd[e * 72] = (bf16_t)(pw & 0xffffu); kd[(e + 1) * 72] = (bf16_t)(pw >> 16); }
        }
        if (C.tid < DK) TOT[(size_t)it * 128 + C.tid] = Gf[63 * LG + C.tid];
        __syncthreads();
        {
            const bf16x8 b0 = *(const bf16x8*)(Vt + (16 * w + r16) * 72 + 8 * g), b1 = *(const bf16x8*)(Vt + (16 * w + r16) * 72 + 32 + 8 * g);
            bf16_t* so = ST + (size_t)it * DK * 128 + (size_t)(16 * w + r16) * DK + 4 * g;
#pragma unroll
            for (int mt = 0; mt < DK / 16; ++mt) {
                const bf16x8 a0 = *(const bf16x8*)(KhT + (16 * mt + r16) * 72 + 8 * g), a1 = *(const bf16x8*)(KhT + (16 * mt + r16) * 72 + 32 + 8 * g);
                f32x4 acc = (f32x4){0.f, 0.f, 0.f, 0.f};
                acc = __builtin_amdgcn_mfma_f32_16x16x32_bf16(a0, b0, acc, 0, 0, 0);
                acc = __builtin_amdgcn_mfma_f32_16x16x32_bf16(a1, b1, acc, 0, 0, 0);
                u32x2 q; q.x = pk2(acc[0], acc[1]); q.y = pk2(acc[2], acc[3]);
                *(u32x2*)(so + 16 * mt) = q;
            }
        }
        __syncthreads();
    }
}

template <int MODE> __device__ __forceinline__ void phase_la_p2(const Ctx& C) {
    typedef LaCfg<MODE> Cf; const Params& p = C.p; constexpr int DK = Cf::DK, NQ = DK / 4;
    bf16_t* ST = (bf16_t*)(p.ws + WS_ST); const float* TOT = (const float*)(p.ws + WS_TOT);
    for (int u = blockIdx.x * NTHR + C.tid; u < 32 * 128 * NQ; u += gridDim.x * NTHR) {
        const int k4 = u % NQ, v = (u / NQ) & 127, bh = u / (NQ * 128);
        float S0 = 0.f, S1 = 0.f, S2 = 0.f, S3 = 0.f;
        bf16_t* base = ST + (size_t)bh * 64 * DK * 128 + (size_t)v * DK + k4 * 4;
        const float* tb = TOT + (size_t)bh * 64 * 128 + k4 * 4;
#pragma unroll 8
        for (int c = 0; c < 64; ++c) {
            u32x2* ptr = (u32x2*)(base + (size_t)c * DK * 128);
            const u32x2 w = *ptr; const f32x4 dc = *(const f32x4*)(tb + c * 128);
            u32x2 o; o.x = pk2(S0, S1); o.y = pk2(S2, S3);
            *ptr = o;
            S0 = S0 * __builtin_amdgcn_exp2f(dc[0]) + bflo(w.x); S1 = S1 * __builtin_amdgcn_exp2f(dc[1]) + bfhi(w.x);
            S2 = S2 * __builtin_amdgcn_exp2f(dc[2]) + bflo(w.y); S3 = S3 * __builtin_amdgcn_exp2f(dc[3]) + bfhi(w.y);
        }
    }
}

template <int MODE> __device__ __forceinline__ void phase_la_p3(const Ctx& C, int l) {
    typedef LaCfg<MODE> Cf; const Params& p = C.p; constexpr int DK = Cf::DK, LQ = Cf::LQ, LG = Cf::LG, NG = Cf::NG, NKS = DK / 32;
    bf16_t* Qb = (bf16_t*)(C.lds + Cf::O_QB); bf16_t* Kb = (bf16_t*)(C.lds + Cf::O_KB); float* Gf = (float*)(C.lds + Cf::O_GF); bf16_t* Vt = (bf16_t*)(C.lds + Cf::O_VT);
    bf16_t* Sc = (bf16_t*)(C.lds + Cf::O_SC); bf16_t* Qe = (bf16_t*)(C.lds + Cf::O_QE); float* segs = (float*)(C.lds + Cf::O_SEG); float* red = (float*)(C.lds + Cf::O_RED);
    const bf16_t* ST = (const bf16_t*)(p.ws + WS_ST); const bf16_t* proj = (const bf16_t*)(p.ws + WS_R1); bf16_t* A = (bf16_t*)(p.ws + WS_A);
    const float* nw = (MODE ? p.hgrn_norm_w : p.gla_norm_w) + (l >> 1) * 128;
    const int r16 = C.lane & 15, g = C.lane >> 4, w = C.wave;
    const f32x4 nw4 = *(const f32x4*)(nw + 16 * w + 4 * g);
    float* par = (float*)(C.lds + Cf::O_PAR);
    LaRaw<MODE> R; int hcur = -1;
    if ((int)blockIdx.x < 2048) la_fetch<MODE, true>(C, (int)blockIdx.x >> 8, ((int)blockIdx.x >> 6) & 3, (int)blockIdx.x & 63, R);
    for (int it = blockIdx.x; it < 2048; it += gridDim.x) {
        const int bh = it >> 6, c = it & 63, b = bh >> 2, h = bh & 3;
        bf16x8 sfr[NKS];
        { const bf16_t* sp = ST + (size_t)it * DK * 128 + (size_t)(16 * w + r16) * DK + 8 * g;
#pragma unroll
          for (int ks = 0; ks < NKS; ++ks) sfr[ks] = *(const bf16x8*)(sp + 32 * ks); }
        if (h != hcur) { la_params<MODE>(C, l, h, par); hcur = h; __syncthreads(); }
        la_store<MODE, true>(C, R, par, Qb, Kb, Gf, Vt);
        { const int nx = it + (int)gridDim.x; if (nx < 2048) la_fetch<MODE, true>(C, nx >> 8, (nx >> 6) & 3, nx & 63, R); }
        for (int u = C.tid; u < 64 * 72 / 8; u += NTHR) *(u32x4*)(Sc + u * 8) = (u32x4){0u, 0u, 0u, 0u};
        __syncthreads();
        la_cumsum<MODE>(C, Gf, segs);
        __syncthreads();
        for (int t = w; t < 10; t += 8) {
            const int I = (t >= 6) ? 3 : (t >= 3) ? 2 : (t >= 1) ? 1 : 0, J = t - I * (I + 1) / 2;
            f32x4 acc = (f32x4){0.f, 0.f, 0.f, 0.f};
#pragma unroll
            for (int ks = 0; ks < NKS; ++ks) {
                const int kc = 32 * ks + 8 * g;
                float gref[8], gj[8], gi[8], kv[8], qv[8];
                ld8f(Gf + (16 * J + 15) * LG + kc, gref); ld8f(Gf + (16 * J + r16) * LG + kc, gj); ld8f(Gf + (16 * I + r16) * LG + kc, gi);
                unpack8(*(const u32x4*)(Kb + (16 * J + r16) * LQ + kc), kv); unpack8(*(const u32x4*)(Qb + (16 * I + r16) * LQ + kc), qv);
#pragma unroll
                for (int e = 0; e < 8; ++e) { kv[e] *= __builtin_amdgcn_exp2f(gref[e] - gj[e]); qv[e] *= __builtin_amdgcn_exp2f(gi[e] - gref[e]); }
                acc = __builtin_amdgcn_mfma_f32_16x16x32_bf16(__builtin_bit_cast(bf16x8, pack8(kv)), __builtin_bit_cast(bf16x8, pack8(qv)), acc, 0, 0, 0);
            }
            if (I == J) {
#pragma unroll
                for (int e = 0; e < 4; ++e) if (4 * g + e > r16) acc[e] = 0.f;
            }
            u32x2 q; q.x = pk2(acc[0], acc[1]); q.y = pk2(acc[2], acc[3]);
            *(u32x2*)(Sc + (16 * I + r16) * 72 + 16 * J + 4 * g) = q;
        }
        for (int u = C.tid; u < 64 * NG; u += NTHR) {
            const int r = u / NG, kk = (u % NG) * 8;
            float qv[8], gi[8]; unpack8(*(const u32x4*)(Qb + r * LQ + kk), qv); ld8f(Gf + r * LG + kk, gi);
#pragma unroll
            for (int e = 0; e < 8; ++e) qv[e] *= __builtin_amdgcn_exp2f(gi[e]);
            *(u32x4*)(Qe + r * LQ + kk) = pack8(qv);
        }
        __syncthreads();
        f32x4 o[4];
        {
            const bf16x8 v0 = *(const bf16x8*)(Vt + (16 * w + r16) * 72 + 8 * g), v1 = *(const bf16x8*)(Vt + (16 * w + r16) * 72 + 32 + 8 * g);
#pragma unroll
            for (int nt = 0; nt < 4; ++nt) {
                f32x4 acc = (f32x4){0.f, 0.f, 0.f, 0.f};
                acc = __builtin_amdgcn_mfma_f32_16x16x32_bf16(v0, *(const bf16x8*)(Sc + (16 * nt + r16) * 72 + 8 * g), acc, 0, 0, 0);
                if (nt >= 2) acc = __builtin_amdgcn_mfma_f32_16x16x32_bf16(v1, *(const bf16x8*)(Sc + (16 * nt + r16) * 72 + 32 + 8 * g), acc, 0, 0, 0);
#pragma unroll
                for (int ks = 0; ks < NKS; ++ks) acc = __builtin_amdgcn_mfma_f32_16x16x32_bf16(sfr[ks], *(const bf16x8*)(Qe + (16 * nt + r16) * LQ + 32 * ks + 8 * g), acc, 0, 0, 0);
                o[nt] = acc;
                float ss = acc[0] * acc[0] + acc[1] * acc[1] + acc[2] * acc[2] + acc[3] * acc[3];
                ss += __shfl_xor(ss, 16); ss += __shfl_xor(ss, 32);
                if (g == 0) red[w * 64 + 16 * nt + r16] = ss;
            }
        }
        __syncthreads();
#pragma unroll
        for (int nt = 0; nt < 4; ++nt) {
            float tot = 0.f;
#pragma unroll
            for (int ww = 0; ww < 8; ++ww) tot += red[ww * 64 + 16 * nt + r16];
            const float rs = rsqrtf(tot * (1.f / 128.f) + 1e-6f);
            const size_t row = (size_t)b * SEQ_ + (size_t)c * 64 + 16 * nt + r16;
            const u32x2 gw = *(const u32x2*)(proj + row * Cf::PITCH + Cf::GCOL + h * 128 + 16 * w + 4 * g);
            u32x2 q; q.x = pk2(o[nt][0] * rs * nw4[0] * siluf_(bflo(gw.x)), o[nt][1] * rs * nw4[1] * siluf_(bfhi(gw.x)));
            q.y = pk2(o[nt][2] * rs * nw4[2] * siluf_(bflo(gw.y)), o[nt][3] * rs * nw4[3] * siluf_(bfhi(gw.y)));
            *(u32x2*)(A + row * 1024 + Cf::OCOL + h * 128 + 16 * w + 4 * g) = q;
        }
        __syncthreads();
    }
}


#define LAS __attribute__((address_space(3)))
#define XB_TMO      128
#define XB_XCNT(j)  (256  + 64 * (j))
#define XB_XSUB(j)  (1280 + 64 * (j))
#define XB_XGEN(j)  (2304 + 64 * (j))
#define XB_TOP      3328
#define XB_TOPGEN   3392
#define XCD_BAR_WORDS 3456
#define XB_SPIN_CAP (1u << 18)

__device__ __forceinline__ unsigned xb_ld(unsigned* p)              { return __hip_atomic_load(p, __ATOMIC_RELAXED, __HIP_MEMORY_SCOPE_AGENT); }
__device__ __forceinline__ unsigned xb_add(unsigned* p, unsigned v) { return __hip_atomic_fetch_add(p, v, __ATOMIC_RELAXED, __HIP_MEMORY_SCOPE_AGENT); }
__device__ __forceinline__ unsigned xb_xcc_id() { return (unsigned)__builtin_amdgcn_s_getreg((3 << 11) | 20) & 0xFu; }
#define XB_SPIN(cond, bar) do { unsigned _sp = 0; while (cond) { __builtin_amdgcn_s_sleep(1); \
    if ((++_sp & 255u) == 0u) { if (xb_ld(&(bar)[XB_TMO])) break; if (_sp > XB_SPIN_CAP) { atomicAdd(&(bar)[XB_TMO], 1u); break; } } } } while (0)

struct XcdBarrier {
    unsigned* bar; unsigned x;
    volatile LAS unsigned* st;
};

__device__ __forceinline__ XcdBarrier xcd_barrier_post(unsigned* bar, volatile LAS unsigned* st) {
    XcdBarrier b; b.bar = bar; b.x = xb_xcc_id(); b.st = st;
    if (threadIdx.x == 0) (void)xb_add(&bar[XB_XCNT(b.x)], 1u);
    return b;
}
__device__ __forceinline__ void xcd_barrier_complete(unsigned* bar, unsigned x, unsigned& nloc, unsigned& nx) {
    const unsigned G = gridDim.x * gridDim.y * gridDim.z;
    unsigned sum, cnt, mine, sp = 0u;
    for (;;) {
        sum = 0u; cnt = 0u; mine = 0u;
#pragma unroll
        for (unsigned j = 0; j < 16; ++j) { const unsigned c = xb_ld(&bar[XB_XCNT(j)]); sum += c; cnt += (c > 0u) ? 1u : 0u; mine = (j == x) ? c : mine; }
        if (sum == G) break;
        __builtin_amdgcn_s_sleep(1);
        if ((++sp & 255u) == 0u) { if (xb_ld(&bar[XB_TMO])) break; if (sp > XB_SPIN_CAP) { atomicAdd(&bar[XB_TMO], 1u); break; } }
    }
    nloc = mine > 0u ? mine : 1u; nx = cnt > 0u ? cnt : 1u;
}

__device__ __forceinline__ void xcd_barrier(const XcdBarrier& b) {
    asm volatile("s_waitcnt vmcnt(0)" ::: "memory");
    __syncthreads();
    if (threadIdx.x == 0) {
        unsigned* bar = b.bar;
        __builtin_amdgcn_s_waitcnt(0);
        unsigned nloc = b.st[0], nx = b.st[1];
        if (nloc == 0u) { xcd_barrier_complete(bar, b.x, nloc, nx); b.st[0] = nloc; b.st[1] = nx; }
        const unsigned old = xb_add(&bar[XB_XSUB(b.x)], 1u);
        const unsigned gen = old / nloc;
        if (old + 1u == (gen + 1u) * nloc) {
            __builtin_amdgcn_fence(__ATOMIC_RELEASE, "agent");
            asm volatile("s_waitcnt vmcnt(0)" ::: "memory");
            const unsigned og = xb_add(&bar[XB_TOP], 1u);
            const unsigned tg = og / nx;
            if (og + 1u == (tg + 1u) * nx) xb_add(&bar[XB_TOPGEN], 1u);
            else XB_SPIN(xb_ld(&bar[XB_TOPGEN]) == tg, bar);
            __builtin_amdgcn_fence(__ATOMIC_ACQUIRE, "agent");
            xb_add(&bar[XB_XGEN(b.x)], 1u);
            asm volatile("s_waitcnt vmcnt(0)" ::: "memory");
        } else {
            XB_SPIN(xb_ld(&bar[XB_XGEN(b.x)]) == gen, bar);
            __builtin_amdgcn_fence(__ATOMIC_ACQUIRE, "agent");
            asm volatile("s_waitcnt vmcnt(0)" ::: "memory");
        }
    }
    __syncthreads();
}

typedef unsigned u32x16 __attribute__((ext_vector_type(16)));
__device__ __forceinline__ void load_params(Params& p) {
    auto kp = __builtin_amdgcn_kernarg_segment_ptr();
    u32x16 a, b, c, d;
    asm volatile("s_load_dwordx16 %0, %4, 0x0\n\ts_load_dwordx16 %1, %4, 0x40\n\ts_load_dwordx16 %2, %4, 0x80\n\ts_load_dwordx16 %3, %4, 0xc0\n\ts_waitcnt lgkmcnt(0)"
                 : "=&s"(a), "=&s"(b), "=&s"(c), "=&s"(d) : "s"(kp) : "memory");
    unsigned long long q[32];
#pragma unroll
    for (int i = 0; i < 8; ++i) { q[i] = ((unsigned long long)a[2 * i + 1] << 32) | a[2 * i]; q[8 + i] = ((unsigned long long)b[2 * i + 1] << 32) | b[2 * i];
        q[16 + i] = ((unsigned long long)c[2 * i + 1] << 32) | c[2 * i]; q[24 + i] = ((unsigned long long)d[2 * i + 1] << 32) | d[2 * i]; }
    p.x = (const float*)q[0]; p.c = (const float*)q[1]; p.positions = (const int*)q[2]; p.mod_w = (const float*)q[3]; p.mod_b = (const float*)q[4]; p.norm_mix_w = (const float*)q[5]; p.norm_ffn_w = (const float*)q[6];
    p.ev_w_in = (const float*)q[7]; p.gla_gate_w = (const float*)q[8]; p.gla_gate_b = (const float*)q[9]; p.gla_norm_w = (const float*)q[10]; p.swa_sinks = (const float*)q[11]; p.ev_w_out = (const float*)q[12];
    p.od_w_in = (const float*)q[13]; p.diff_lambda = (const float*)q[14]; p.diff_norm_w = (const float*)q[15]; p.hgrn_lb_logits = (const float*)q[16]; p.hgrn_norm_w = (const float*)q[17]; p.od_w_out = (const float*)q[18];
    p.ffn_w_in = (const float*)q[19]; p.ffn_conv_w = (const float*)q[20]; p.ffn_conv_b = (const float*)q[21]; p.ffn_w_out = (const float*)q[22]; p.final_norm_w = (const float*)q[23];
    p.out = (float*)q[24]; p.ws = (unsigned char*)q[25];
}

#ifndef REP_SYNC
#define REP_SYNC 1
#endif
#ifndef REP_G
#define REP_G 1
#endif
#ifndef REP_R
#define REP_R 1
#endif
#ifndef REP_LA
#define REP_LA 1
#endif
#ifndef REP_AT
#define REP_AT 1
#endif
#ifndef REP_SM
#define REP_SM 1
#endif
__global__ void __launch_bounds__(NTHR, 2) fwd_megakernel(Params pin) {
    extern __shared__ __attribute__((aligned(16))) unsigned char lds[];
    cg::grid_group grid = cg::this_grid();
    Ctx C; C.lds = lds; C.tid = threadIdx.x; C.lane = C.tid & 63; C.wave = __builtin_amdgcn_readfirstlane(C.tid >> 6);
    C.gw = blockIdx.x * 8 + C.wave; C.ngw = gridDim.x * 8;
    PG8_LAS unsigned char* ldsg = (PG8_LAS unsigned char*)lds;
    volatile LAS unsigned* bst = (volatile LAS unsigned*)(ldsg + (LDS_BYTES - 64));
    if (threadIdx.x < 2) bst[threadIdx.x] = 0u;
    __syncthreads();
    XcdBarrier xbar = xcd_barrier_post((unsigned*)(pin.ws + WS_BAR), bst);
#define GSYNC() do { for (int rs_ = 0; rs_ < REP_SYNC; ++rs_) xcd_barrier(xbar); } while (0)
#define RP() do { load_params(C.p); C.tid = otid_(); C.lane = C.tid & 63; C.wave = __builtin_amdgcn_readfirstlane(C.tid >> 6); C.gw = blockIdx.x * 8 + C.wave; } while (0)
#define WSP(off) (C.p.ws + (off))

#ifndef NO_PRO
    for (int rep_ = 0; rep_ < REP_SM; ++rep_) { RP(); phase_prologue(C); }
#endif
    grid.sync();
#pragma unroll 1
    for (int l = 0; l < 4; ++l) {
        const bool even = !(l & 1);
#ifndef NO_CONV
        for (int rep_ = 0; rep_ < REP_SM; ++rep_) { RP(); phase_convert(C, l); }
#endif
#ifndef NO_NORM
        for (int rep_ = 0; rep_ < REP_SM; ++rep_) { RP(); phase_norm(C, (l == 0) ? C.p.x : C.p.out, C.p.norm_mix_w + l * 1024, (const float*)WSP(WS_MOD) + (size_t)l * 8 * 6144, 0, 1024, (bf16_t*)WSP(WS_A)); }
#endif
        GSYNC();
        {
            RP();
            const int N = even ? 2560 : 3584;
            pg8::Gemm g{(const bf16_t*)WSP(WS_A), (const bf16_t*)WSP(WS_WIN), T_, N, 1024}; pg8::StaticOrder S; S.init(T_, N, (int)gridDim.x, (int)blockIdx.x);
            pg8::EpiProj E{(bf16_t*)WSP(WS_R1), N, even ? 0x7C000u : 0xFFu, even ? 0x3C000u : 0xFu, QSCALE_, (const float*)WSP(WS_COS), (const float*)WSP(WS_SIN)};
#ifndef NO_GPROJ
            for (int rep_ = 0; rep_ < REP_G; ++rep_) pg8::gemm_phase<pg8::EpiProj, pg8::StaticOrder, true, true>(ldsg, g, S, E);
#endif
        }
        GSYNC();
        if (even) {
#ifndef NO_SWA
            for (int rep_ = 0; rep_ < REP_AT; ++rep_) { RP(); phase_swa(C, l); }
#endif
#ifndef NO_P1
            for (int rep_ = 0; rep_ < REP_LA; ++rep_) { RP(); phase_la_p1<0>(C, l); }
#endif
            GSYNC();
#ifndef NO_P2
            RP(); phase_la_p2<0>(C);
#endif
            GSYNC();
#ifndef NO_P3
            for (int rep_ = 0; rep_ < REP_LA; ++rep_) { RP(); phase_la_p3<0>(C, l); }
#endif
        } else {
            for (int rep_ = 0; rep_ < REP_AT; ++rep_) {
                RP();
                const bf16_t* R1 = (const bf16_t*)WSP(WS_R1); bf16_t* X2 = (bf16_t*)WSP(WS_X2);
                const int G = (int)gridDim.x, bid = (int)blockIdx.x;
#pragma unroll 1
                for (int i = 0; i * G < 2048; ++i) {
                    const int L = i * G + ((i & 1) ? (G - 1 - bid) : bid);
                    if (L >= 2048) continue;
                    const int qb = 15 - (L >> 7), bh = L & 127, b = bh >> 4, hv = bh & 15;
                    const attn_body::bf16* Q = (const attn_body::bf16*)(R1 + (hv >> 1) * 64);
                    const attn_body::bf16* K = (const attn_body::bf16*)(R1 + 512 + (hv >> 1) * 64);
                    const attn_body::bf16* V = (const attn_body::bf16*)(R1 + 1024 + (hv >> 2) * 128 + (hv & 1) * 64);
#ifndef NO_ATTN
                    attn_body::attn_unit<8>(b, hv, qb, Q, K, V, (attn_body::bf16*)(X2 + hv * 64), (char*)lds);
#endif
                }
            }
#ifndef NO_P1
            for (int rep_ = 0; rep_ < REP_LA; ++rep_) { RP(); phase_la_p1<1>(C, l); }
#endif
            GSYNC();
#ifndef NO_P2
            RP(); phase_la_p2<1>(C);
#endif
#ifndef NO_COMB
            RP(); phase_diff_combine(C, l);
#endif
            GSYNC();
#ifndef NO_P3
            for (int rep_ = 0; rep_ < REP_LA; ++rep_) { RP(); phase_la_p3<1>(C, l); }
#endif
        }
        GSYNC();
        {
            RP();
            pg8::Gemm g{(const bf16_t*)WSP(WS_A), (const bf16_t*)WSP(WS_WOUT), T_, 1024, 1024}; pg8::StaticOrder S; S.init(T_, 1024, (int)gridDim.x, (int)blockIdx.x);
            pg8::EpiRes E{(l == 0) ? C.p.x : C.p.out, C.p.out, (const float*)WSP(WS_MOD) + (size_t)l * 8 * 6144 + 2048};
#ifndef NO_GRES
            for (int rep_ = 1; rep_ < REP_R; ++rep_) { pg8::EpiRes E2{(l == 0) ? C.p.x : C.p.out, (float*)WSP(WS_X2), (const float*)WSP(WS_MOD) + (size_t)l * 8 * 6144 + 2048}; pg8::gemm_phase<pg8::EpiRes, pg8::StaticOrder, true, true>(ldsg, g, S, E2); }
            pg8::gemm_phase<pg8::EpiRes, pg8::StaticOrder, true, true>(ldsg, g, S, E);
#endif
        }
        GSYNC();
#ifndef NO_NORM
        for (int rep_ = 0; rep_ < REP_SM; ++rep_) { RP(); phase_norm(C, C.p.out, C.p.norm_ffn_w + l * 1024, (const float*)WSP(WS_MOD) + (size_t)l * 8 * 6144, 3072, 4096, (bf16_t*)WSP(WS_A)); }
#endif
        GSYNC();
        {
            RP();
            pg8::Gemm g{(const bf16_t*)WSP(WS_A), (const bf16_t*)WSP(WS_FIN), T_, 5632, 1024}; pg8::StaticOrder S; S.init(T_, 5632, (int)gridDim.x, (int)blockIdx.x);
            pg8::EpiFfn E{(bf16_t*)WSP(WS_R1), (float*)WSP(WS_HP), (float*)WSP(WS_HU), (float*)WSP(WS_HA), C.p.ffn_conv_w + (size_t)l * 3 * DFF_, C.p.ffn_conv_b + (size_t)l * DFF_};
#ifndef NO_GFFN
            for (int rep_ = 0; rep_ < REP_G; ++rep_) pg8::gemm_phase<pg8::EpiFfn, pg8::StaticOrder, true, true>(ldsg, g, S, E);
#endif
        }
        GSYNC();
#ifndef NO_FIX
        for (int rep_ = 0; rep_ < REP_SM; ++rep_) { RP(); phase_ffn_fixup(C, l); }
#endif
        GSYNC();
        {
            RP();
            pg8::Gemm g{(const bf16_t*)WSP(WS_R1), (const bf16_t*)WSP(WS_FOUT), T_, 1024, DFF_}; pg8::StaticOrder S; S.init(T_, 1024, (int)gridDim.x, (int)blockIdx.x);
            pg8::EpiRes E{C.p.out, C.p.out, (const float*)WSP(WS_MOD) + (size_t)l * 8 * 6144 + 5120};
#ifndef NO_GRES
            for (int rep_ = 1; rep_ < REP_R; ++rep_) { pg8::EpiRes E2{C.p.out, (float*)WSP(WS_X2), (const float*)WSP(WS_MOD) + (size_t)l * 8 * 6144 + 5120}; pg8::gemm_phase<pg8::EpiRes, pg8::StaticOrder, true, true>(ldsg, g, S, E2); }
            pg8::gemm_phase<pg8::EpiRes, pg8::StaticOrder, true, true>(ldsg, g, S, E);
#endif
        }
        GSYNC();
    }
    RP(); phase_final_norm(C, C.p.out, C.p.final_norm_w);
}

extern "C" void kernel_launch(void* const* d_in, const int* in_sizes, int n_in, void* d_out, int out_size, void* d_ws, size_t ws_size, hipStream_t stream) {
    static int grid_blocks = 0;
    if (grid_blocks == 0) {
        if (n_in != 24 || ws_size < WS_END) { fprintf(stderr, "kernel_launch: unexpected n_in %d / ws %zu\n", n_in, ws_size); grid_blocks = -1; return; }
        int dev = 0, cus = 0, per_cu = 0;
        hipGetDevice(&dev); hipDeviceGetAttribute(&cus, hipDeviceAttributeMultiprocessorCount, dev);
        if (hipFuncSetAttribute((const void*)fwd_megakernel, hipFuncAttributeMaxDynamicSharedMemorySize, LDS_BYTES) != hipSuccess) { fprintf(stderr, "kernel_launch: hipFuncSetAttribute failed\n"); grid_blocks = -1; return; }
        if (hipOccupancyMaxActiveBlocksPerMultiprocessor(&per_cu, (const void*)fwd_megakernel, NTHR, LDS_BYTES) != hipSuccess || per_cu < 1) { fprintf(stderr, "kernel_launch: occupancy query gave %d\n", per_cu); per_cu = 1; }
        (void)hipGetLastError();
        grid_blocks = cus * per_cu;
    }
    if (grid_blocks < 0) return;
    Params p{};
    p.x = (const float*)d_in[0]; p.c = (const float*)d_in[1]; p.positions = (const int*)d_in[2]; p.mod_w = (const float*)d_in[3]; p.mod_b = (const float*)d_in[4];
    p.norm_mix_w = (const float*)d_in[5]; p.norm_ffn_w = (const float*)d_in[6]; p.ev_w_in = (const float*)d_in[7]; p.gla_gate_w = (const float*)d_in[8];
    p.gla_gate_b = (const float*)d_in[9]; p.gla_norm_w = (const float*)d_in[10]; p.swa_sinks = (const float*)d_in[11]; p.ev_w_out = (const float*)d_in[12];
    p.od_w_in = (const float*)d_in[13]; p.diff_lambda = (const float*)d_in[14]; p.diff_norm_w = (const float*)d_in[15]; p.hgrn_lb_logits = (const float*)d_in[16];
    p.hgrn_norm_w = (const float*)d_in[17]; p.od_w_out = (const float*)d_in[18]; p.ffn_w_in = (const float*)d_in[19]; p.ffn_conv_w = (const float*)d_in[20];
    p.ffn_conv_b = (const float*)d_in[21]; p.ffn_w_out = (const float*)d_in[22]; p.final_norm_w = (const float*)d_in[23];
    p.out = (float*)d_out; p.ws = (unsigned char*)d_ws;
    if (hipMemsetAsync((char*)d_ws + WS_BAR, 0, 16384, stream) != hipSuccess) { fprintf(stderr, "kernel_launch: memset failed\n"); return; }
    void* args[] = {&p};
    hipError_t e = hipLaunchCooperativeKernel((const void*)fwd_megakernel, dim3(grid_blocks), dim3(NTHR), args, LDS_BYTES, stream);
    if (e != hipSuccess) fprintf(stderr, "cooperative launch failed: %s (grid %d)\n", hipGetErrorString(e), grid_blocks);
}
```

Measured before the change: 5.813 ms.

## Fuse RMSNorm into residual GEMM epilogues and fold adaLN shift into GEMM bias

The standalone row-norm phases are removed. The residual GEMM epilogue now writes the next layer's norm-scaled bf16 activations and accumulates per-row sum of squares with atomics. The following projection and FFN GEMM epilogues apply the rsqrt row scale and a precomputed per-batch bias (shift times weight), which phase_convert now computes. This removes full-tensor read/write passes and two grid syncs per layer. The cost is extra atomics, a bias precompute inside convert, and next-layer weight conversion overlapped into the FFN fixup phase, which needs a second FOUT buffer.

```diff
diff --git a/kernel.hip b/kernel.hip
--- a/kernel.hip
+++ b/kernel.hip
@@ -390,7 +390,8 @@
 constexpr size_t MiB_ = 1u << 20;
 constexpr size_t WS_MOD = 0, WS_COS = 1 * MiB_, WS_SIN = 2 * MiB_, WS_BAR = 3 * MiB_;
 constexpr size_t WS_WIN = 4 * MiB_, WS_WOUT = 11 * MiB_, WS_FIN = 13 * MiB_, WS_FOUT = 24 * MiB_;
-constexpr size_t WS_A = 32 * MiB_, WS_X2 = 96 * MiB_, WS_ST = 160 * MiB_, WS_TOT = 224 * MiB_, WS_R1 = 226 * MiB_, WS_END = 450 * MiB_;
+constexpr size_t WS_A = 32 * MiB_, WS_X2 = 96 * MiB_, WS_ST = 160 * MiB_, WS_TOT = 224 * MiB_, WS_R1 = 226 * MiB_, WS_BIAS = 450 * MiB_, WS_ROWSS = 452 * MiB_, WS_FOUT2 = 454 * MiB_, WS_END = 460 * MiB_;
+constexpr int BIAS_L = 8 * (3584 + 5632);
 constexpr size_t WS_HP = WS_ST, WS_HU = WS_ST + 12 * MiB_, WS_HA = WS_ST + 24 * MiB_;
 constexpr float LOG2E_ = 1.4426950408889634f;
 constexpr float QSCALE_ = 0.125f * 1.4426950408889634f;
@@ -421,11 +422,18 @@
 namespace pg8 {
 struct EpiProj {
     static constexpr bool PERM = true, AFTER_DRAIN = false;
-    bf16_t* O; int ldc; unsigned ropemask; unsigned scalemask; float scale; const float* cs; const float* sn;
+    bf16_t* O; int ldc; unsigned ropemask; unsigned scalemask; float scale; const float* cs; const float* sn; const float* rowss; const float* bias;
     __device__ __forceinline__ void operator()(const f32x4 (&acc)[2][2][4][2], const Unit& u, int wr, int wc, int fr, int fq) const {
         const int row0 = u.pm * BM + wr * 64 + fr; const int col0 = u.pn * BM + wc * 32 + 8 * fq;
+        float rs[2][4];
+#pragma unroll
+        for (int ai = 0; ai < 2; ++ai)
+#pragma unroll
+            for (int m = 0; m < 4; ++m) rs[ai][m] = rsqrtf(rowss[row0 + ai * HALF + m * 16] * (1.f / 1024.f) + 1e-6f);
+        const float* bp = bias + (size_t)((u.pm * BM) >> 12) * ldc + col0;
 #pragma unroll
         for (int bj = 0; bj < 2; ++bj) {
+            const f32x4 bv0 = *(const f32x4*)(bp + bj * HALF), bv1 = *(const f32x4*)(bp + bj * HALF + 4);
             const int grp = u.pn * 2 + bj;
             const bool rope = ((ropemask >> grp) & 1u) && ((wc & 1) == 0);
             const float sc = ((scalemask >> grp) & 1u) ? scale : 1.f;
@@ -434,7 +442,7 @@
 #pragma unroll
                 for (int m = 0; m < 4; ++m) {
                     const int row = row0 + ai * HALF + m * 16;
-                    f32x4 v0 = acc[ai][bj][m][0], v1 = acc[ai][bj][m][1];
+                    f32x4 v0 = acc[ai][bj][m][0] * rs[ai][m] + bv0, v1 = acc[ai][bj][m][1] * rs[ai][m] + bv1;
                     if (rope) {
                         const f32x4 c0 = *(const f32x4*)(cs + (size_t)row * 8), c1 = *(const f32x4*)(cs + (size_t)row * 8 + 4);
                         const f32x4 s0 = *(const f32x4*)(sn + (size_t)row * 8), s1 = *(const f32x4*)(sn + (size_t)row * 8 + 4);
@@ -457,15 +465,18 @@
 struct EpiRes {
     static constexpr bool PERM = false, AFTER_DRAIN = false;
     const float* xin; float* xout; const float* gate;
+    bf16_t* Aout; const float* nw; const float* sc; float* rowss;
     __device__ __forceinline__ void operator()(const f32x4 (&acc)[2][2][4][2], const Unit& u, int wr, int wc, int fr, int fq) const {
         const int col0 = u.pn * BM + wc * 32 + 4 * fq;
-        const float* g = gate + (size_t)((u.pm * BM) >> 12) * 6144 + col0;
-        f32x4 gv[2][2];
+        const size_t boff = (size_t)((u.pm * BM) >> 12) * 6144 + col0;
+        f32x4 gv[2][2], wsc[2][2];
 #pragma unroll
         for (int bj = 0; bj < 2; ++bj)
 #pragma unroll
-            for (int n = 0; n < 2; ++n) gv[bj][n] = *(const f32x4*)(g + bj * HALF + n * 16);
-        const size_t off0 = (size_t)(u.pm * BM + wr * 64 + fr) * 1024 + col0;
+            for (int n = 0; n < 2; ++n) { gv[bj][n] = *(const f32x4*)(gate + boff + bj * HALF + n * 16);
+                if (Aout) wsc[bj][n] = *(const f32x4*)(nw + col0 + bj * HALF + n * 16) * (*(const f32x4*)(sc + boff + bj * HALF + n * 16) + 1.f); }
+        const int rowb = u.pm * BM + wr * 64 + fr;
+        const size_t off0 = (size_t)rowb * 1024 + col0;
         f32x4 xb[2][2][2];
 #pragma unroll
         for (int bj = 0; bj < 2; ++bj)
@@ -482,17 +493,31 @@
                     for (int n = 0; n < 2; ++n) xb[(grp + 1) & 1][bj][n] = *(const f32x4*)(xin + offn + bj * HALF + n * 16);
             }
             const size_t off = off0 + (size_t)(ai * HALF + m * 16) * 1024;
+            float ss = 0.f;
 #pragma unroll
             for (int bj = 0; bj < 2; ++bj)
 #pragma unroll
-                for (int n = 0; n < 2; ++n) *(f32x4*)(xout + off + bj * HALF + n * 16) = xb[grp & 1][bj][n] + gv[bj][n] * acc[ai][bj][m][n];
+                for (int n = 0; n < 2; ++n) {
+                    const f32x4 xn = xb[grp & 1][bj][n] + gv[bj][n] * acc[ai][bj][m][n];
+                    *(f32x4*)(xout + off + bj * HALF + n * 16) = xn;
+                    if (Aout) {
+                        ss += (xn[0] * xn[0] + xn[1] * xn[1]) + (xn[2] * xn[2] + xn[3] * xn[3]);
+                        const f32x4 a = xn * wsc[bj][n];
+                        u32x2 q; q.x = pk2(a[0], a[1]); q.y = pk2(a[2], a[3]);
+                        *(u32x2*)(Aout + off + bj * HALF + n * 16) = q;
+                    }
+                }
+            if (Aout) {
+                ss += __shfl_xor(ss, 16); ss += __shfl_xor(ss, 32);
+                if (fq == 0) atomicAdd(rowss + rowb + ai * HALF + m * 16, ss);
+            }
             asm volatile("" ::: "memory");
         }
     }
 };
 struct EpiFfn {
     static constexpr bool PERM = true, AFTER_DRAIN = false;
-    bf16_t* G; float* HP; float* HU; float* HA; const float* cw; const float* cb;
+    bf16_t* G; float* HP; float* HU; float* HA; const float* cw; const float* cb; const float* rowss; const float* bias;
     __device__ __forceinline__ void operator()(const f32x4 (&acc)[2][2][4][2], const Unit& u, int wr, int wc, int fr, int fq) const {
         const int ch0 = u.pn * 128 + wc * 32 + 8 * fq;
         f32x4 w0[2], w1[2], w2[2], bb[2];
@@ -500,18 +525,24 @@
         for (int n = 0; n < 2; ++n) { w0[n] = *(const f32x4*)(cw + ch0 + 4 * n); w1[n] = *(const f32x4*)(cw + DFF_ + ch0 + 4 * n); w2[n] = *(const f32x4*)(cw + 2 * DFF_ + ch0 + 4 * n); bb[n] = *(const f32x4*)(cb + ch0 + 4 * n); }
         const int lane = fr + 16 * fq;
         const int src1 = (lane & ~15) | ((fr + 15) & 15), src2 = (lane & ~15) | ((fr + 14) & 15);
+        const float* bp = bias + (size_t)((u.pm * BM) >> 12) * 5632 + u.pn * BM + wc * 32 + 8 * fq;
+        f32x4 ba[2], bu[2];
+#pragma unroll
+        for (int n = 0; n < 2; ++n) { ba[n] = *(const f32x4*)(bp + 4 * n); bu[n] = *(const f32x4*)(bp + HALF + 4 * n); }
 #pragma unroll
         for (int ai = 0; ai < 2; ++ai) {
             const int seg = u.pm * 4 + ai * 2 + wr;
+            f32x4 aprev[2]; aprev[0] = (f32x4){0.f, 0.f, 0.f, 0.f}; aprev[1] = (f32x4){0.f, 0.f, 0.f, 0.f};
 #pragma unroll
             for (int m = 0; m < 4; ++m) {
                 const int row = u.pm * BM + ai * HALF + wr * 64 + m * 16 + fr;
-                f32x4 val[2];
+                const float rs = rsqrtf(rowss[row] * (1.f / 1024.f) + 1e-6f);
+                f32x4 val[2], acur[2];
 #pragma unroll
                 for (int n = 0; n < 2; ++n) {
-                    const f32x4 a = acc[ai][0][m][n];
-                    f32x4 ap = (f32x4){0.f, 0.f, 0.f, 0.f};
-                    if (m > 0) ap = acc[ai][0][m > 0 ? m - 1 : 0][n];
+                    const f32x4 a = acc[ai][0][m][n] * rs + ba[n];
+                    acur[n] = a;
+                    const f32x4 ap = aprev[n];
 #pragma unroll
                     for (int e = 0; e < 4; ++e) {
                         const float t1 = (fr == 15) ? ap[e] : a[e];
@@ -520,7 +551,7 @@
                         val[n][e] = w2[n][e] * a[e] + w1[n][e] * p1 + w0[n][e] * p2 + bb[n][e];
                     }
                 }
-                const f32x4 u0 = acc[ai][1][m][0], u1 = acc[ai][1][m][1];
+                const f32x4 u0 = acc[ai][1][m][0] * rs + bu[0], u1 = acc[ai][1][m][1] * rs + bu[1];
                 f32x4 g0, g1;
 #pragma unroll
                 for (int e = 0; e < 4; ++e) { g0[e] = siluf_(val[0][e]) * u0[e]; g1[e] = siluf_(val[1][e]) * u1[e]; }
@@ -533,8 +564,9 @@
                 }
                 if (m == 3 && fr >= 14) {
                     const size_t ho = (size_t)(seg * 2 + (fr - 14)) * DFF_ + ch0;
-                    *(f32x4*)(HA + ho) = acc[ai][0][3][0]; *(f32x4*)(HA + ho + 4) = acc[ai][0][3][1];
+                    *(f32x4*)(HA + ho) = acur[0]; *(f32x4*)(HA + ho + 4) = acur[1];
                 }
+                aprev[0] = acur[0]; aprev[1] = acur[1];
                 asm volatile("" ::: "memory");
             }
         }
@@ -573,6 +605,12 @@
           mod[(size_t)(l * 8 + b) * 6144 + j] = s + p.mod_b[l * 6144 + j]; }
         __syncthreads();
     }
+    {
+        u32x4* zb = (u32x4*)(p.ws + WS_BIAS); const int nzb = 4 * BIAS_L * 4 / 16;
+        for (int i = blockIdx.x * NTHR + tid; i < nzb; i += gridDim.x * NTHR) zb[i] = (u32x4){0u, 0u, 0u, 0u};
+        u32x4* zr = (u32x4*)(p.ws + WS_ROWSS);
+        for (int i = blockIdx.x * NTHR + tid; i < 8 * T_ * 4 / 16; i += gridDim.x * NTHR) zr[i] = (u32x4){0u, 0u, 0u, 0u};
+    }
     float* cs = (float*)(p.ws + WS_COS); float* sn = (float*)(p.ws + WS_SIN);
     const float invf[8] = {1.0f, 0.1939227432012558f, 0.03760603070259094f, 0.007292664609849453f, 0.0014142135623842478f, 0.00027424818836152554f, 5.3182957344688475e-05f, 1.0313385246263351e-05f};
     for (int r = blockIdx.x * NTHR + tid; r < T_; r += gridDim.x * NTHR) {
@@ -603,8 +641,8 @@
 }
 __device__ __forceinline__ void phase_convert(const Ctx& C, int l) {
     const Params& p = C.p; const int j = l >> 1; const bool even = !(l & 1);
-    float* scr = (float*)(C.lds + C.wave * 16384);
-    bf16_t* WIN = (bf16_t*)(p.ws + WS_WIN); bf16_t* WOUT = (bf16_t*)(p.ws + WS_WOUT); bf16_t* FIN = (bf16_t*)(p.ws + WS_FIN); bf16_t* FOUT = (bf16_t*)(p.ws + WS_FOUT);
+    float* scr = (float*)(C.lds + C.wave * 8704);
+    bf16_t* WIN = (bf16_t*)(p.ws + WS_WIN); bf16_t* WOUT = (bf16_t*)(p.ws + WS_WOUT); bf16_t* FIN = (bf16_t*)(p.ws + WS_FIN); bf16_t* FOUT = (bf16_t*)(p.ws + ((l & 1) ? WS_FOUT2 : WS_FOUT));
     const int nA = even ? 80 : 112;
     const int IA = 16 * nA, IB = 16 * 32, IC = 16 * 176, ID = 44 * 32;
     const float* win = even ? p.ev_w_in + (size_t)j * 1024 * 2320 : p.od_w_in + (size_t)j * 1024 * 3584;
@@ -624,6 +662,50 @@
         r -= IC;
         { const int kb = r / 32, nb = r % 32; tr_item(fout, 1024, nb * 32, FOUT, 2816, nb * 32, kb * 64, scr, C.lane); }
     }
+    {
+        float* shl = (float*)(C.lds + 69632);
+        const float* modl = (const float*)(p.ws + WS_MOD) + (size_t)l * 8 * 6144;
+        __syncthreads();
+        for (int i2 = C.tid; i2 < 2 * 8192; i2 += NTHR) { const int which = i2 >> 13, k = (i2 >> 3) & 1023, b = i2 & 7; shl[i2] = modl[(size_t)b * 6144 + (which ? 3072 : 0) + k]; }
+        __syncthreads();
+        float* bias_in = (float*)(p.ws + WS_BIAS) + (size_t)l * BIAS_L; float* bias_ff = bias_in + 8 * 3584;
+        const int Nin = even ? 2560 : 3584, Nsrc = even ? 2320 : 3584;
+        const float* gwp = p.gla_gate_w + (size_t)j * 16 * 256;
+        for (int u = blockIdx.x * NTHR + C.tid; u < (Nin + 5632) * 16; u += gridDim.x * NTHR) {
+            const bool ff = u >= Nin * 16; const int uu = ff ? u - Nin * 16 : u, N = ff ? 5632 : Nin, n = uu % N, kp = uu / N;
+            float a[8];
+#pragma unroll
+            for (int b = 0; b < 8; ++b) a[b] = 0.f;
+            const float* shp = shl + (ff ? 8192 : 0) + kp * 64 * 8;
+            if (!ff && even && n >= 512 && n < 768) {
+                float g[16];
+#pragma unroll
+                for (int r = 0; r < 16; ++r) g[r] = gwp[r * 256 + (n - 512)];
+                for (int k = 0; k < 64; ++k) {
+                    const float* wr = win + (size_t)(kp * 64 + k) * 2320 + 1536;
+                    float wv = 0.f;
+#pragma unroll
+                    for (int r = 0; r < 16; ++r) wv += wr[r] * g[r];
+                    const f32x4 s0 = *(const f32x4*)(shp + k * 8), s1 = *(const f32x4*)(shp + k * 8 + 4);
+                    a[0] += s0[0] * wv; a[1] += s0[1] * wv; a[2] += s0[2] * wv; a[3] += s0[3] * wv; a[4] += s1[0] * wv; a[5] += s1[1] * wv; a[6] += s1[2] * wv; a[7] += s1[3] * wv;
+                }
+            } else {
+                int sc; const float* W; int Ns;
+                if (ff) { const int pn = n >> 8, jj = n & 255; sc = (jj < 128) ? pn * 128 + jj : 2816 + pn * 128 + (jj - 128); W = fin; Ns = 5632; }
+                else { sc = n; if (even) { if (n >= 1792) sc = n - 240; else if (n >= 768) sc = n - 256; } W = win; Ns = Nsrc; }
+                const float* wp = W + (size_t)(kp * 64) * Ns + sc;
+#pragma unroll 8
+                for (int k = 0; k < 64; ++k) {
+                    const float wv = wp[(size_t)k * Ns];
+                    const f32x4 s0 = *(const f32x4*)(shp + k * 8), s1 = *(const f32x4*)(shp + k * 8 + 4);
+                    a[0] += s0[0] * wv; a[1] += s0[1] * wv; a[2] += s0[2] * wv; a[3] += s0[3] * wv; a[4] += s1[0] * wv; a[5] += s1[1] * wv; a[6] += s1[2] * wv; a[7] += s1[3] * wv;
+                }
+            }
+            float* bo = (ff ? bias_ff : bias_in) + n;
+#pragma unroll
+            for (int b = 0; b < 8; ++b) atomicAdd(bo + (size_t)b * N, a[b]);
+        }
+    }
     if (even) {
         const float* gw = p.gla_gate_w + (size_t)j * 16 * 256;
         for (int u = blockIdx.x * NTHR + C.tid; u < 256 * 128; u += gridDim.x * NTHR) {
@@ -645,20 +727,21 @@
     }
 }
 
-__device__ __forceinline__ void phase_norm(const Ctx& C, const float* xin, const float* w, const float* modl, int shoff, int scoff, bf16_t* out) {
+__device__ __forceinline__ void phase_prep(const Ctx& C, const float* xin, const float* w, const float* modl, int scoff, bf16_t* out, float* rowss) {
     for (int row = C.gw; row < T_; row += C.ngw) {
         const f32x4* xr = (const f32x4*)(xin + (size_t)row * 1024) + C.lane;
         f32x4 v[4]; float ss = 0.f;
 #pragma unroll
         for (int j = 0; j < 4; ++j) { v[j] = xr[64 * j]; ss += (v[j].x * v[j].x + v[j].y * v[j].y) + (v[j].z * v[j].z + v[j].w * v[j].w); }
-        const float rs = rsqrtf(wave_sum(ss) * (1.f / 1024.f) + 1e-6f);
+        ss = wave_sum(ss);
+        if (C.lane == 0) rowss[row] = ss;
         const float* mb = modl + (size_t)(row >> 12) * 6144;
         u32x2* o8 = (u32x2*)(out + (size_t)row * 1024) + C.lane;
 #pragma unroll
         for (int j = 0; j < 4; ++j) {
             const int col = 4 * C.lane + 256 * j;
-            const f32x4 w4 = *(const f32x4*)(w + col), sc = *(const f32x4*)(mb + scoff + col), sh = *(const f32x4*)(mb + shoff + col);
-            const f32x4 y = (v[j] * rs) * w4 * (sc + 1.f) + sh;
+            const f32x4 w4 = *(const f32x4*)(w + col), sc = *(const f32x4*)(mb + scoff + col);
+            const f32x4 y = v[j] * w4 * (sc + 1.f);
             u32x2 q; q.x = pk2(y.x, y.y); q.y = pk2(y.z, y.w); o8[64 * j] = q;
         }
     }
@@ -1162,45 +1245,30 @@
 #define RP() do { load_params(C.p); C.tid = otid_(); C.lane = C.tid & 63; C.wave = __builtin_amdgcn_readfirstlane(C.tid >> 6); C.gw = blockIdx.x * 8 + C.wave; } while (0)
 #define WSP(off) (C.p.ws + (off))
 
-#ifndef NO_PRO
-    for (int rep_ = 0; rep_ < REP_SM; ++rep_) { RP(); phase_prologue(C); }
-#endif
+    RP(); phase_prologue(C);
     grid.sync();
+    RP(); phase_convert(C, 0);
+    RP(); phase_prep(C, C.p.x, C.p.norm_mix_w, (const float*)WSP(WS_MOD), 1024, (bf16_t*)WSP(WS_A), (float*)WSP(WS_ROWSS));
+    GSYNC();
 #pragma unroll 1
     for (int l = 0; l < 4; ++l) {
         const bool even = !(l & 1);
-#ifndef NO_CONV
-        for (int rep_ = 0; rep_ < REP_SM; ++rep_) { RP(); phase_convert(C, l); }
-#endif
-#ifndef NO_NORM
-        for (int rep_ = 0; rep_ < REP_SM; ++rep_) { RP(); phase_norm(C, (l == 0) ? C.p.x : C.p.out, C.p.norm_mix_w + l * 1024, (const float*)WSP(WS_MOD) + (size_t)l * 8 * 6144, 0, 1024, (bf16_t*)WSP(WS_A)); }
-#endif
-        GSYNC();
         {
             RP();
             const int N = even ? 2560 : 3584;
             pg8::Gemm g{(const bf16_t*)WSP(WS_A), (const bf16_t*)WSP(WS_WIN), T_, N, 1024}; pg8::StaticOrder S; S.init(T_, N, (int)gridDim.x, (int)blockIdx.x);
-            pg8::EpiProj E{(bf16_t*)WSP(WS_R1), N, even ? 0x7C000u : 0xFFu, even ? 0x3C000u : 0xFu, QSCALE_, (const float*)WSP(WS_COS), (const float*)WSP(WS_SIN)};
-#ifndef NO_GPROJ
+            pg8::EpiProj E{(bf16_t*)WSP(WS_R1), N, even ? 0x7C000u : 0xFFu, even ? 0x3C000u : 0xFu, QSCALE_, (const float*)WSP(WS_COS), (const float*)WSP(WS_SIN),
+                           (const float*)WSP(WS_ROWSS) + (size_t)(2 * l) * T_, (const float*)WSP(WS_BIAS) + (size_t)l * BIAS_L};
             for (int rep_ = 0; rep_ < REP_G; ++rep_) pg8::gemm_phase<pg8::EpiProj, pg8::StaticOrder, true, true>(ldsg, g, S, E);
-#endif
         }
         GSYNC();
         if (even) {
-#ifndef NO_SWA
             for (int rep_ = 0; rep_ < REP_AT; ++rep_) { RP(); phase_swa(C, l); }
-#endif
-#ifndef NO_P1
             for (int rep_ = 0; rep_ < REP_LA; ++rep_) { RP(); phase_la_p1<0>(C, l); }
-#endif
             GSYNC();
-#ifndef NO_P2
             RP(); phase_la_p2<0>(C);
-#endif
             GSYNC();
-#ifndef NO_P3
             for (int rep_ = 0; rep_ < REP_LA; ++rep_) { RP(); phase_la_p3<0>(C, l); }
-#endif
         } else {
             for (int rep_ = 0; rep_ < REP_AT; ++rep_) {
                 RP();
@@ -1214,62 +1282,42 @@
                     const attn_body::bf16* Q = (const attn_body::bf16*)(R1 + (hv >> 1) * 64);
                     const attn_body::bf16* K = (const attn_body::bf16*)(R1 + 512 + (hv >> 1) * 64);
                     const attn_body::bf16* V = (const attn_body::bf16*)(R1 + 1024 + (hv >> 2) * 128 + (hv & 1) * 64);
-#ifndef NO_ATTN
                     attn_body::attn_unit<8>(b, hv, qb, Q, K, V, (attn_body::bf16*)(X2 + hv * 64), (char*)lds);
-#endif
                 }
             }
-#ifndef NO_P1
             for (int rep_ = 0; rep_ < REP_LA; ++rep_) { RP(); phase_la_p1<1>(C, l); }
-#endif
             GSYNC();
-#ifndef NO_P2
             RP(); phase_la_p2<1>(C);
-#endif
-#ifndef NO_COMB
             RP(); phase_diff_combine(C, l);
-#endif
             GSYNC();
-#ifndef NO_P3
             for (int rep_ = 0; rep_ < REP_LA; ++rep_) { RP(); phase_la_p3<1>(C, l); }
-#endif
         }
         GSYNC();
         {
             RP();
+            const float* modl = (const float*)WSP(WS_MOD) + (size_t)l * 8 * 6144;
             pg8::Gemm g{(const bf16_t*)WSP(WS_A), (const bf16_t*)WSP(WS_WOUT), T_, 1024, 1024}; pg8::StaticOrder S; S.init(T_, 1024, (int)gridDim.x, (int)blockIdx.x);
-            pg8::EpiRes E{(l == 0) ? C.p.x : C.p.out, C.p.out, (const float*)WSP(WS_MOD) + (size_t)l * 8 * 6144 + 2048};
-#ifndef NO_GRES
-            for (int rep_ = 1; rep_ < REP_R; ++rep_) { pg8::EpiRes E2{(l == 0) ? C.p.x : C.p.out, (float*)WSP(WS_X2), (const float*)WSP(WS_MOD) + (size_t)l * 8 * 6144 + 2048}; pg8::gemm_phase<pg8::EpiRes, pg8::StaticOrder, true, true>(ldsg, g, S, E2); }
+            pg8::EpiRes E{(l == 0) ? C.p.x : C.p.out, C.p.out, modl + 2048, (bf16_t*)WSP(WS_X2), C.p.norm_ffn_w + l * 1024, modl + 4096, (float*)WSP(WS_ROWSS) + (size_t)(2 * l + 1) * T_};
             pg8::gemm_phase<pg8::EpiRes, pg8::StaticOrder, true, true>(ldsg, g, S, E);
-#endif
-        }
-        GSYNC();
-#ifndef NO_NORM
-        for (int rep_ = 0; rep_ < REP_SM; ++rep_) { RP(); phase_norm(C, C.p.out, C.p.norm_ffn_w + l * 1024, (const float*)WSP(WS_MOD) + (size_t)l * 8 * 6144, 3072, 4096, (bf16_t*)WSP(WS_A)); }
-#endif
+        }
         GSYNC();
         {
             RP();
-            pg8::Gemm g{(const bf16_t*)WSP(WS_A), (const bf16_t*)WSP(WS_FIN), T_, 5632, 1024}; pg8::StaticOrder S; S.init(T_, 5632, (int)gridDim.x, (int)blockIdx.x);
-            pg8::EpiFfn E{(bf16_t*)WSP(WS_R1), (float*)WSP(WS_HP), (float*)WSP(WS_HU), (float*)WSP(WS_HA), C.p.ffn_conv_w + (size_t)l * 3 * DFF_, C.p.ffn_conv_b + (size_t)l * DFF_};
-#ifndef NO_GFFN
+            pg8::Gemm g{(const bf16_t*)WSP(WS_X2), (const bf16_t*)WSP(WS_FIN), T_, 5632, 1024}; pg8::StaticOrder S; S.init(T_, 5632, (int)gridDim.x, (int)blockIdx.x);
+            pg8::EpiFfn E{(bf16_t*)WSP(WS_R1), (float*)WSP(WS_HP), (float*)WSP(WS_HU), (float*)WSP(WS_HA), C.p.ffn_conv_w + (size_t)l * 3 * DFF_, C.p.ffn_conv_b + (size_t)l * DFF_,
+                          (const float*)WSP(WS_ROWSS) + (size_t)(2 * l + 1) * T_, (const float*)WSP(WS_BIAS) + (size_t)l * BIAS_L + 8 * 3584};
             for (int rep_ = 0; rep_ < REP_G; ++rep_) pg8::gemm_phase<pg8::EpiFfn, pg8::StaticOrder, true, true>(ldsg, g, S, E);
-#endif
         }
         GSYNC();
-#ifndef NO_FIX
-        for (int rep_ = 0; rep_ < REP_SM; ++rep_) { RP(); phase_ffn_fixup(C, l); }
-#endif
+        RP(); phase_ffn_fixup(C, l);
+        if (l < 3) { RP(); phase_convert(C, l + 1); }
         GSYNC();
         {
             RP();
-            pg8::Gemm g{(const bf16_t*)WSP(WS_R1), (const bf16_t*)WSP(WS_FOUT), T_, 1024, DFF_}; pg8::StaticOrder S; S.init(T_, 1024, (int)gridDim.x, (int)blockIdx.x);
-            pg8::EpiRes E{C.p.out, C.p.out, (const float*)WSP(WS_MOD) + (size_t)l * 8 * 6144 + 5120};
-#ifndef NO_GRES
-            for (int rep_ = 1; rep_ < REP_R; ++rep_) { pg8::EpiRes E2{C.p.out, (float*)WSP(WS_X2), (const float*)WSP(WS_MOD) + (size_t)l * 8 * 6144 + 5120}; pg8::gemm_phase<pg8::EpiRes, pg8::StaticOrder, true, true>(ldsg, g, S, E2); }
+            const float* modl = (const float*)WSP(WS_MOD) + (size_t)l * 8 * 6144;
+            pg8::Gemm g{(const bf16_t*)WSP(WS_R1), (const bf16_t*)WSP((l & 1) ? WS_FOUT2 : WS_FOUT), T_, 1024, DFF_}; pg8::StaticOrder S; S.init(T_, 1024, (int)gridDim.x, (int)blockIdx.x);
+            pg8::EpiRes E{C.p.out, C.p.out, modl + 5120, (l < 3) ? (bf16_t*)WSP(WS_A) : (bf16_t*)nullptr, C.p.norm_mix_w + ((l + 1) & 3) * 1024, modl + 6144 * 8 + 1024, (float*)WSP(WS_ROWSS) + (size_t)((2 * l + 2) & 7) * T_};
             pg8::gemm_phase<pg8::EpiRes, pg8::StaticOrder, true, true>(ldsg, g, S, E);
-#endif
         }
         GSYNC();
     }
```

Result: no change. 5.800 ms (-0.2%).
